# Kernel optimization log

Hardware: AMD Instinct MI355X
Metric: run time of the kernel (lower is better)

## Reference

```python
"""One inference step of a hybrid chunk-causal streaming encoder (YOCO-style dual path), DEPTH layers.
CHUNK = 64 frames; a frame reads its own chunk and everything earlier.

Layers 0..N_A_LAYERS-1 (mixer A):
  h += GatedDeltaNet(RMSNorm(h))   one combined input projection -> [q|k|v|z|beta|a],
         causal depthwise conv (width 4) + SiLU on q/k/v, L2-normalised q/k,
         per-v-head decay g = -exp(A_log) * softplus(a + dt_bias), beta = sigmoid,
         delta rule S_t = e^{g_t} S_{t-1} (I - beta_t k_t k_t^T) + beta_t k_t v_t^T, o_t = S_t^T q_t
         (exact per-token recurrence evaluated in 64-frame blocks, WY form),
         gated RMSNorm (RMSNorm(o) * silu(z)), output projection.
  h += ConvFFN(RMSNorm(h))         up-projection to [gate|value], causal depthwise conv width 3
         (+bias), silu(gate) * value, down-projection.
Shared K/V (once, after the last A layer incl. its ConvFFN): RMSNorm(h, kv_norm) @ w_kv ->
  K (B, L, 2*DIFF_HEADS, DIFF_HEAD_DIM), V (B, L, DIFF_HEADS, 2*DIFF_HEAD_DIM).
Layers N_A_LAYERS..DEPTH-1 (mixer B):
  h += DiffAttn(RMSNorm(h))        own query projection, two softmax maps per head over the shared
         K/V with T5 relative-position bias (32 buckets, one table shared by all layers) and the
         block-causal chunk mask, (A1 - lambda A2) V, per-head RMSNorm * (1 - lambda_init), out proj.
  h += ConvFFN(RMSNorm(h))
y = RMSNorm(h, final_norm)

Inputs:
  x_prompt        (BATCH, SEQ, D_MODEL)          positions 0..SEQ-1, fresh streams
  x_sample        (DEC_BATCH, DEC_SEQ, D_MODEL)  positions PAST_LEN..PAST_LEN+DEC_SEQ-1
  state_gdn       (N_A_LAYERS, DEC_BATCH, GDN_V_HEADS, GDN_HEAD_K, GDN_HEAD_V)  delta-rule matrices
  state_gdn_conv  (N_A_LAYERS, DEC_BATCH, GDN_CONV-1, GDN_QKV_W)  last pre-conv q/k/v rows
  state_ffn_conv  (DEPTH, DEC_BATCH, FFN_CONV-1, 2*D_FF)          last up-projected rows
  cache_k         (DEC_BATCH, PAST_LEN, 2*DIFF_HEADS, DIFF_HEAD_DIM)  shared K rows
  cache_v         (DEC_BATCH, PAST_LEN, DIFF_HEADS, 2*DIFF_HEAD_DIM)  shared V rows
  then the weights.
Returns the tuple
  (y_prompt (BATCH, SEQ, D_MODEL), y_sample (DEC_BATCH, DEC_SEQ, D_MODEL),
   p_state_gdn (N_A_LAYERS, BATCH, GDN_V_HEADS, GDN_HEAD_K, GDN_HEAD_V),
   p_state_gdn_conv (N_A_LAYERS, BATCH, GDN_CONV-1, GDN_QKV_W),
   p_state_ffn_conv (DEPTH, BATCH, FFN_CONV-1, 2*D_FF),
   p_k (BATCH, SEQ, 2*DIFF_HEADS, DIFF_HEAD_DIM), p_v (BATCH, SEQ, DIFF_HEADS, 2*DIFF_HEAD_DIM),
   s_state_gdn (N_A_LAYERS, DEC_BATCH, ...), s_state_gdn_conv (N_A_LAYERS, DEC_BATCH, ...),
   s_state_ffn_conv (DEPTH, DEC_BATCH, ...),
   s_k (DEC_BATCH, DEC_SEQ, 2*DIFF_HEADS, DIFF_HEAD_DIM), s_v (DEC_BATCH, DEC_SEQ, DIFF_HEADS, 2*DIFF_HEAD_DIM))
"""
import math
import jax
import jax.numpy as jnp
from jax import lax

D_MODEL = 2048
BATCH = 2
SEQ = 8192
DEPTH = 2
DEC_BATCH = 16
DEC_SEQ = 16
PAST_LEN = 2048

CHUNK = 64
QBLOCK = 128
N_A_LAYERS = DEPTH // 2
N_B_LAYERS = DEPTH - N_A_LAYERS
GDN_HEAD_K = 128
GDN_HEAD_V = 128
GDN_K_HEADS = D_MODEL // 128
GDN_V_HEADS = 2 * GDN_K_HEADS
GDN_QK_W = GDN_K_HEADS * GDN_HEAD_K
GDN_V_W = GDN_V_HEADS * GDN_HEAD_V
GDN_QKV_W = 2 * GDN_QK_W + GDN_V_W
GDN_IN_W = GDN_QKV_W + GDN_V_W + 2 * GDN_V_HEADS
GDN_CONV = 4
DIFF_HEAD_DIM = 128
DIFF_HEADS = D_MODEL // 256
DIFF_QK_W = 2 * DIFF_HEADS * DIFF_HEAD_DIM
DIFF_V_W = DIFF_HEADS * 2 * DIFF_HEAD_DIM
DIFF_SUBLN_EPS = 1e-5
NUM_BUCKETS = 32
MAX_DISTANCE = 128
D_FF = 11 * D_MODEL // 4
FFN_CONV = 3
NORM_EPS = 1e-6
NEG_INF = -1e30


def _rmsnorm(x, g, eps=NORM_EPS):
    xf = x.astype(jnp.float32)
    y = xf * lax.rsqrt(jnp.mean(xf * xf, axis=-1, keepdims=True) + eps)
    return (y * g.astype(jnp.float32)).astype(x.dtype)


def _l2norm(x):
    return x * lax.rsqrt(jnp.sum(x * x, axis=-1, keepdims=True) + 1e-6)


def _causal_dwconv(x, w, buf):
    L = x.shape[1]
    width = w.shape[0]
    xp = jnp.concatenate([buf.astype(x.dtype), x], axis=1)
    y = xp[:, 0:L] * w[0]
    for i in range(1, width):
        y = y + xp[:, i:i + L] * w[i]
    return y, xp[:, xp.shape[1] - (width - 1):]


def _gated_delta_rule(q, k, v, g, beta, S0):
    B, L, H, DK = q.shape
    DV = v.shape[-1]
    c = min(CHUNK, L)
    n = L // c

    def blk(t):
        return jnp.moveaxis(t.reshape((B, n, c, H) + t.shape[3:]), 3, 2)

    q, k, v, g, beta = blk(q), blk(k), blk(v), blk(g), blk(beta)
    G = jnp.cumsum(g, axis=-1)
    idx = jnp.arange(c)
    incl = idx[:, None] >= idx[None, :]
    strict = idx[:, None] > idx[None, :]
    dec_incl = jnp.exp(jnp.where(incl, G[..., :, None] - G[..., None, :], -jnp.inf))
    dec_strict = jnp.where(strict, dec_incl, 0.0)
    A = beta[..., :, None] * jnp.einsum('bnhid,bnhjd->bnhij', k, k) * dec_strict
    eye = jnp.eye(c, dtype=jnp.float32)
    rhs = jnp.concatenate([beta[..., None] * v, (beta * jnp.exp(G))[..., None] * k], axis=-1)
    sol = lax.linalg.triangular_solve(A + eye, rhs, left_side=True, lower=True, unit_diagonal=True)
    u_v, w = sol[..., :DV], sol[..., DV:]
    P = jnp.einsum('bnhid,bnhjd->bnhij', q, k) * dec_incl
    q_g = q * jnp.exp(G)[..., None]
    k_d = k * jnp.exp(G[..., -1:] - G)[..., None]
    g_last = jnp.exp(G[..., -1])

    def step(S, xs):
        u_v_c, w_c, P_c, q_g_c, k_d_c, g_last_c = xs
        u = u_v_c - jnp.einsum('bhck,bhkv->bhcv', w_c, S)
        o = jnp.einsum('bhck,bhkv->bhcv', q_g_c, S) + jnp.einsum('bhij,bhjv->bhiv', P_c, u)
        S = g_last_c[..., None, None] * S + jnp.einsum('bhck,bhcv->bhkv', k_d_c, u)
        return S, o

    xs = tuple(jnp.moveaxis(t, 1, 0) for t in (u_v, w, P, q_g, k_d, g_last))
    S, o = lax.scan(step, S0, xs)
    o = jnp.transpose(o, (1, 0, 3, 2, 4)).reshape(B, L, H, DV)
    return o, S


def _gdn_mixer(xn, S0, conv_buf, w_in, w_conv, a_log, dt_bias, out_norm, w_out):
    B, L, _ = xn.shape
    proj = xn @ w_in
    o0 = GDN_QKV_W
    o1 = o0 + GDN_V_W
    o2 = o1 + GDN_V_HEADS
    qkv, z, b, a = proj[..., :o0], proj[..., o0:o1], proj[..., o1:o2], proj[..., o2:]
    qkv, new_buf = _causal_dwconv(qkv, w_conv, conv_buf)
    qkv = jax.nn.silu(qkv).astype(jnp.float32)
    rep = GDN_V_HEADS // GDN_K_HEADS
    q = _l2norm(qkv[..., :GDN_QK_W].reshape(B, L, GDN_K_HEADS, GDN_HEAD_K)) * (GDN_HEAD_K ** -0.5)
    k = _l2norm(qkv[..., GDN_QK_W:2 * GDN_QK_W].reshape(B, L, GDN_K_HEADS, GDN_HEAD_K))
    q = jnp.repeat(q, rep, axis=2)
    k = jnp.repeat(k, rep, axis=2)
    v = qkv[..., 2 * GDN_QK_W:].reshape(B, L, GDN_V_HEADS, GDN_HEAD_V)
    beta = jax.nn.sigmoid(b.astype(jnp.float32))
    g = -jnp.exp(a_log.astype(jnp.float32)) * jax.nn.softplus(a.astype(jnp.float32) + dt_bias.astype(jnp.float32))
    o, S = _gated_delta_rule(q, k, v, g, beta, S0.astype(jnp.float32))
    o = _rmsnorm(o, out_norm) * jax.nn.silu(z.astype(jnp.float32)).reshape(B, L, GDN_V_HEADS, GDN_HEAD_V)
    y = o.reshape(B, L, GDN_V_W).astype(xn.dtype) @ w_out
    return y, S.astype(xn.dtype), new_buf


def _conv_ffn(xn, buf, w_up, w_conv, b_conv, w_down):
    u, new_buf = _causal_dwconv(xn @ w_up, w_conv, buf)
    u = u + b_conv
    gate, val = u[..., :D_FF], u[..., D_FF:]
    return (jax.nn.silu(gate) * val) @ w_down, new_buf


def _t5_bucket(rel):
    half = NUM_BUCKETS // 2
    exact = half // 2
    n = jnp.abs(rel)
    large = exact + (jnp.log(jnp.maximum(n, 1).astype(jnp.float32) / exact)
                     / math.log(MAX_DISTANCE / exact) * (half - exact)).astype(jnp.int32)
    large = jnp.minimum(large, half - 1)
    return jnp.where(rel > 0, half, 0) + jnp.where(n < exact, n, large)


def _diff_core(q, k, v, q_pos, k_pos, rel_bias, lam):
    logits = jnp.einsum('bqhmd,bkhmd->bhmqk', q, k, preferred_element_type=jnp.float32) * (DIFF_HEAD_DIM ** -0.5)
    bias = rel_bias[_t5_bucket(k_pos[None, :] - q_pos[:, None])].astype(jnp.float32)
    bias = jnp.transpose(bias, (2, 0, 1))[None, :, None]
    visible = (k_pos[None, :] // CHUNK) <= (q_pos[:, None] // CHUNK)
    p = jax.nn.softmax(jnp.where(visible, logits + bias, NEG_INF), axis=-1)
    wts = p[:, :, 0] - lam * p[:, :, 1]
    return jnp.einsum('bhqk,bkhe->bqhe', wts.astype(v.dtype), v)


def _attend_blocks(q, k, v, q_pos, k_pos, rel_bias, lam):
    B, L = q.shape[:2]
    nb = L // QBLOCK
    qb = jnp.swapaxes(q.reshape((B, nb, QBLOCK) + q.shape[2:]), 0, 1)
    pb = q_pos.reshape(nb, QBLOCK)
    ob = lax.map(lambda t: _diff_core(t[0], k, v, t[1], k_pos, rel_bias, lam), (qb, pb))
    return jnp.swapaxes(ob, 0, 1).reshape((B, L) + ob.shape[3:])


def _diff_mixer(xn, k_all, v_all, q_pos, k_pos, w_q, lq1, lk1, lq2, lk2, sub_norm, w_o, rel_bias, lam_init, sweep):
    B, L, _ = xn.shape
    q = (xn @ w_q).reshape(B, L, DIFF_HEADS, 2, DIFF_HEAD_DIM)
    k = k_all.reshape(B, k_all.shape[1], DIFF_HEADS, 2, DIFF_HEAD_DIM)
    f32 = jnp.float32
    lam = (jnp.exp(jnp.sum(lq1.astype(f32) * lk1.astype(f32)))
           - jnp.exp(jnp.sum(lq2.astype(f32) * lk2.astype(f32))) + lam_init)
    if sweep:
        o = _attend_blocks(q, k, v_all, q_pos, k_pos, rel_bias, lam)
    else:
        o = _diff_core(q, k, v_all, q_pos, k_pos, rel_bias, lam)
    o = _rmsnorm(o, sub_norm, eps=DIFF_SUBLN_EPS) * (1.0 - lam_init)
    return o.reshape(B, L, DIFF_V_W) @ w_o


def _trunk(x, pos0, st_gdn, st_gdn_conv, st_ffn_conv, cache_k, cache_v, p):
    B, L, _ = x.shape
    fresh = cache_k is None
    q_pos = pos0 + jnp.arange(L, dtype=jnp.int32)
    new_S, new_gconv, new_fconv = [], [], []
    k_sh = None
    v_sh = None
    h = x
    for layer in range(DEPTH):
        if layer < N_A_LAYERS:
            i = layer
            S0 = jnp.zeros((B, GDN_V_HEADS, GDN_HEAD_K, GDN_HEAD_V), x.dtype) if fresh else st_gdn[i]
            cb = jnp.zeros((B, GDN_CONV - 1, GDN_QKV_W), x.dtype) if fresh else st_gdn_conv[i]
            o, S, cb_new = _gdn_mixer(_rmsnorm(h, p['a_norm'][i]), S0, cb, p['a_w_in'][i], p['a_w_conv'][i],
                                      p['a_log'][i], p['a_dt_bias'][i], p['a_out_norm'][i], p['a_w_out'][i])
            h = h + o
            new_S.append(S)
            new_gconv.append(cb_new)
        else:
            j = layer - N_A_LAYERS
            lam_init = 0.8 - 0.6 * math.exp(-0.3 * layer)
            if fresh:
                k_all, v_all, k_pos = k_sh, v_sh, q_pos
            else:
                k_all = jnp.concatenate([cache_k, k_sh], axis=1)
                v_all = jnp.concatenate([cache_v, v_sh], axis=1)
                k_pos = jnp.arange(cache_k.shape[1] + L, dtype=jnp.int32)
            o = _diff_mixer(_rmsnorm(h, p['b_norm'][j]), k_all, v_all, q_pos, k_pos, p['b_w_q'][j],
                            p['b_lam_q1'][j], p['b_lam_k1'][j], p['b_lam_q2'][j], p['b_lam_k2'][j],
                            p['b_sub_norm'][j], p['b_w_o'][j], p['rel_bias'], lam_init, fresh)
            h = h + o
        fb = jnp.zeros((B, FFN_CONV - 1, 2 * D_FF), x.dtype) if fresh else st_ffn_conv[layer]
        o, fb_new = _conv_ffn(_rmsnorm(h, p['f_norm'][layer]), fb, p['f_w_up'][layer], p['f_w_conv'][layer],
                              p['f_b_conv'][layer], p['f_w_down'][layer])
        h = h + o
        new_fconv.append(fb_new)
        if layer == N_A_LAYERS - 1:
            kv = _rmsnorm(h, p['kv_norm']) @ p['w_kv']
            k_sh = kv[..., :DIFF_QK_W].reshape(B, L, 2 * DIFF_HEADS, DIFF_HEAD_DIM)
            v_sh = kv[..., DIFF_QK_W:].reshape(B, L, DIFF_HEADS, 2 * DIFF_HEAD_DIM)
    y = _rmsnorm(h, p['final_norm'])
    return y, jnp.stack(new_S), jnp.stack(new_gconv), jnp.stack(new_fconv), k_sh, v_sh


def setup_inputs(seed: int = 0) -> dict:
    key = jax.random.key(seed)
    ks = iter(list(jax.random.split(key, 48)))
    f32 = jnp.float32

    def nrm(shape, scale):
        return scale * jax.random.normal(next(ks), shape, f32)

    def gain(shape):
        return 1.0 + 0.01 * jax.random.normal(next(ks), shape, f32)

    dt = jnp.exp(jax.random.uniform(next(ks), (N_A_LAYERS, GDN_V_HEADS), f32,
                                    minval=math.log(1e-3), maxval=math.log(0.1)))
    return {
        'x_prompt': nrm((BATCH, SEQ, D_MODEL), 1.0),
        'x_sample': nrm((DEC_BATCH, DEC_SEQ, D_MODEL), 1.0),
        'state_gdn': nrm((N_A_LAYERS, DEC_BATCH, GDN_V_HEADS, GDN_HEAD_K, GDN_HEAD_V), 0.1),
        'state_gdn_conv': nrm((N_A_LAYERS, DEC_BATCH, GDN_CONV - 1, GDN_QKV_W), 1.0),
        'state_ffn_conv': nrm((DEPTH, DEC_BATCH, FFN_CONV - 1, 2 * D_FF), 1.0),
        'cache_k': nrm((DEC_BATCH, PAST_LEN, 2 * DIFF_HEADS, DIFF_HEAD_DIM), 1.0),
        'cache_v': nrm((DEC_BATCH, PAST_LEN, DIFF_HEADS, 2 * DIFF_HEAD_DIM), 1.0),
        'a_norm': gain((N_A_LAYERS, D_MODEL)),
        'a_w_in': nrm((N_A_LAYERS, D_MODEL, GDN_IN_W), D_MODEL ** -0.5),
        'a_w_conv': nrm((N_A_LAYERS, GDN_CONV, GDN_QKV_W), 0.5),
        'a_log': jnp.log(jax.random.uniform(next(ks), (N_A_LAYERS, GDN_V_HEADS), f32, minval=1.0, maxval=16.0)),
        'a_dt_bias': dt + jnp.log(-jnp.expm1(-dt)),
        'a_out_norm': gain((N_A_LAYERS, GDN_HEAD_V)),
        'a_w_out': nrm((N_A_LAYERS, GDN_V_W, D_MODEL), GDN_V_W ** -0.5),
        'kv_norm': gain((D_MODEL,)),
        'w_kv': nrm((D_MODEL, DIFF_QK_W + DIFF_V_W), D_MODEL ** -0.5),
        'b_norm': gain((N_B_LAYERS, D_MODEL)),
        'b_w_q': nrm((N_B_LAYERS, D_MODEL, DIFF_QK_W), D_MODEL ** -0.5),
        'b_lam_q1': nrm((N_B_LAYERS, DIFF_HEAD_DIM), 0.1),
        'b_lam_k1': nrm((N_B_LAYERS, DIFF_HEAD_DIM), 0.1),
        'b_lam_q2': nrm((N_B_LAYERS, DIFF_HEAD_DIM), 0.1),
        'b_lam_k2': nrm((N_B_LAYERS, DIFF_HEAD_DIM), 0.1),
        'b_sub_norm': gain((N_B_LAYERS, 2 * DIFF_HEAD_DIM)),
        'b_w_o': nrm((N_B_LAYERS, DIFF_V_W, D_MODEL), DIFF_V_W ** -0.5),
        'rel_bias': nrm((NUM_BUCKETS, DIFF_HEADS), 0.5),
        'f_norm': gain((DEPTH, D_MODEL)),
        'f_w_up': nrm((DEPTH, D_MODEL, 2 * D_FF), D_MODEL ** -0.5),
        'f_w_conv': nrm((DEPTH, FFN_CONV, 2 * D_FF), FFN_CONV ** -0.5),
        'f_b_conv': nrm((DEPTH, 2 * D_FF), 0.02),
        'f_w_down': nrm((DEPTH, D_FF, D_MODEL), D_FF ** -0.5),
        'final_norm': gain((D_MODEL,)),
    }


def reference(x_prompt, x_sample, state_gdn, state_gdn_conv, state_ffn_conv, cache_k, cache_v,
              a_norm, a_w_in, a_w_conv, a_log, a_dt_bias, a_out_norm, a_w_out,
              kv_norm, w_kv, b_norm, b_w_q, b_lam_q1, b_lam_k1, b_lam_q2, b_lam_k2, b_sub_norm, b_w_o,
              rel_bias, f_norm, f_w_up, f_w_conv, f_b_conv, f_w_down, final_norm):
    p = {
        'a_norm': a_norm, 'a_w_in': a_w_in, 'a_w_conv': a_w_conv, 'a_log': a_log,
        'a_dt_bias': a_dt_bias, 'a_out_norm': a_out_norm, 'a_w_out': a_w_out,
        'kv_norm': kv_norm, 'w_kv': w_kv,
        'b_norm': b_norm, 'b_w_q': b_w_q, 'b_lam_q1': b_lam_q1, 'b_lam_k1': b_lam_k1,
        'b_lam_q2': b_lam_q2, 'b_lam_k2': b_lam_k2, 'b_sub_norm': b_sub_norm, 'b_w_o': b_w_o,
        'rel_bias': rel_bias,
        'f_norm': f_norm, 'f_w_up': f_w_up, 'f_w_conv': f_w_conv, 'f_b_conv': f_b_conv,
        'f_w_down': f_w_down, 'final_norm': final_norm,
    }
    y_prompt, p_gdn, p_gdn_conv, p_ffn_conv, p_k, p_v = _trunk(
        x_prompt, 0, None, None, None, None, None, p)
    y_sample, s_gdn, s_gdn_conv, s_ffn_conv, s_k, s_v = _trunk(
        x_sample, cache_k.shape[1], state_gdn, state_gdn_conv, state_ffn_conv, cache_k, cache_v, p)
    return (y_prompt, y_sample, p_gdn, p_gdn_conv, p_ffn_conv, p_k, p_v,
            s_gdn, s_gdn_conv, s_ffn_conv, s_k, s_v)
```

## Files before the change

kernel.hip:

```cpp
#include <hip/hip_runtime.h>
#include <cstdio>
#include <cstdint>

constexpr int DM = 2048;
constexpr int SEQ = 8192, NB = 2, MP = NB * SEQ;
constexpr int DECB = 16, DECS = 16, MS = DECB * DECS;
constexpr int PAST = 2048;
constexpr int M = MP + MS;
constexpr int QKVW = 8192, VW = 4096, INW = 12352, INWP = 12544;
constexpr int DFF = 5632, UPW = 11264;
constexpr int NITEM_P = NB * 128 * 32, NITEM = NITEM_P + DECB * 32;
constexpr size_t O_Y = 0, O_PGDN = 34078720, O_PGC = 35127296, O_PFC = 35176448, O_PK = 35266560, O_PV = 68820992,
                 O_SGDN = 102375424, O_SGC = 110764032, O_SFC = 111157248, O_SK = 111878144, O_SV = 112402432, O_END = 112926720;
namespace pg8 {
#define PG8_LAS __attribute__((address_space(3)))
typedef unsigned short bf16_t;
typedef short bf16x8 __attribute__((ext_vector_type(8)));
typedef float f32x4 __attribute__((ext_vector_type(4)));
typedef unsigned u32x4 __attribute__((ext_vector_type(4)));
constexpr int BM = 256, BK = 64, HALF = 128, HTB = HALF * BK * 2  , STAGE_BYTES = 8 * HTB, NXCD = 8, WGM = 8;

__host__ __device__ __forceinline__ int lds_byte(int r, int c) { const int st = (r >> 4) * 2 + (c >> 5), rr = r & 15, cc = c & 31, ob = rr * 64 + cc * 2; return st * 1024 + (ob ^ (((ob >> 9) & 1) << 5)); }
__host__ __device__ __forceinline__ void stage_rc(int b, int& R, int& C) { const int st = b / 1024, sb = b % 1024, swz = sb ^ (((sb >> 9) & 1) << 5); R = (st >> 1) * 16 + swz / 64; C = (st & 1) * 32 + (swz % 64) / 2; }
__host__ __device__ __forceinline__ int perm32(int rho) { const int n = rho >> 4, i = rho & 15; return 8 * (i >> 2) + 4 * n + (i & 3); }

struct Unit { int pm, pn; };
struct Gemm { const bf16_t* A; const bf16_t* Bt; int M, N, K; };

struct StaticOrder {
    int nM, nN, nwg, G, c;
    __host__ __device__ void init(int M, int N, int G_, int c_) { nM = M / BM; nN = N / BM; nwg = nM * nN; G = G_; c = c_; }
    __host__ __device__ bool next(int i, Unit& u) const {
        const long L = (long)i * G + c; if (L >= nwg) return false;
        int wgid = (int)L; { const int q = nwg / NXCD, r = nwg % NXCD, xcd = wgid % NXCD, off = wgid / NXCD; wgid = (xcd < r ? xcd * (q + 1) : r * (q + 1) + (xcd - r) * q) + off; }
        const int nig = WGM * nN, gid = wgid / nig, fm = gid * WGM, gsz = (nM - fm) < WGM ? (nM - fm) : WGM;
        u.pm = fm + ((wgid % nig) % gsz); u.pn = (wgid % nig) / gsz; return true;
    }
    __device__ __forceinline__ void a_ready(const Unit&) const {}
    __device__ __forceinline__ void done(const Unit&) const {}
};

typedef float f32x2 __attribute__((ext_vector_type(2)));
typedef __bf16 bf16v2 __attribute__((ext_vector_type(2)));
typedef unsigned u32x2 __attribute__((ext_vector_type(2)));
__device__ __forceinline__ unsigned cvt_pk_bf16(float lo, float hi) { const f32x2 v = {lo, hi}; return __builtin_bit_cast(unsigned, __builtin_convertvector(v, bf16v2)); }

__device__ __forceinline__ void row_rstd(const float* ssq, int row0, int fq, float (&rs)[2][4]) {
#pragma unroll
    for (int ai = 0; ai < 2; ++ai)
#pragma unroll
        for (int m = 0; m < 4; ++m) {
            const float* p = ssq + (size_t)(row0 + ai * HALF + m * 16) * 32 + fq * 8;
            const f32x4 a = *(const f32x4*)p, b = *(const f32x4*)(p + 4);
            float s = ((a[0] + a[1]) + (a[2] + a[3])) + ((b[0] + b[1]) + (b[2] + b[3]));
            s += __shfl_xor(s, 16); s += __shfl_xor(s, 32);
            rs[ai][m] = rsqrtf(s * (1.0f / 2048.0f) + 1e-6f);
        }
}
struct EpiBf {
    static constexpr bool PERM = true, AFTER_DRAIN = false;
    const float* ssq; bf16_t* O0; int ld0, nc0; bf16_t* O1; int ld1, nc1; float* F2; int ld2, nc2;
    __device__ __forceinline__ void operator()(const f32x4 (&acc)[2][2][4][2], const Unit& u, int wr, int wc, int fr, int fq) const {
        const int row0 = u.pm * BM + wr * 64 + fr; const int colt = u.pn * BM;
        float rs[2][4]; row_rstd(ssq, row0, fq, rs);
        if (colt < nc0 + nc1) {
            bf16_t* base; int ld;
            if (colt < nc0) { base = O0 + colt; ld = ld0; } else { base = O1 + (colt - nc0); ld = ld1; }
            const int col0 = wc * 32 + 8 * fq;
#pragma unroll
            for (int ai = 0; ai < 2; ++ai)
#pragma unroll
                for (int m = 0; m < 4; ++m) { bf16_t* rowp = base + (size_t)(row0 + ai * HALF + m * 16) * ld + col0; const float r = rs[ai][m];
#pragma unroll
                    for (int bj = 0; bj < 2; ++bj) { const f32x4 v0 = acc[ai][bj][m][0] * r, v1 = acc[ai][bj][m][1] * r;
                        u32x4 w; w.x = cvt_pk_bf16(v0[0], v0[1]); w.y = cvt_pk_bf16(v0[2], v0[3]); w.z = cvt_pk_bf16(v1[0], v1[1]); w.w = cvt_pk_bf16(v1[2], v1[3]);
                        *(u32x4*)(rowp + bj * HALF) = w; } }
        } else if (colt == nc0 + nc1 && F2 != nullptr && wc * 32 < nc2) {
#pragma unroll
            for (int ai = 0; ai < 2; ++ai)
#pragma unroll
                for (int m = 0; m < 4; ++m) { float* rowp = F2 + (size_t)(row0 + ai * HALF + m * 16) * ld2 + wc * 32 + 8 * fq; const float r = rs[ai][m];
                    *(f32x4*)(rowp) = acc[ai][0][m][0] * r; *(f32x4*)(rowp + 4) = acc[ai][0][m][1] * r; }
        }
    }
};
struct EpiRes {
    static constexpr bool PERM = false, AFTER_DRAIN = false;
    const float* base0; const float* base1; float* out; bf16_t* hb; float* ssq;
    __device__ __forceinline__ void operator()(const f32x4 (&acc)[2][2][4][2], const Unit& u, int wr, int wc, int fr, int fq) const {
        const int row0 = u.pm * BM + wr * 64 + fr, col0 = u.pn * BM + wc * 32 + 4 * fq;
        const float* bs = (u.pm * BM < MP) ? base0 : base1;
#pragma unroll
        for (int ai = 0; ai < 2; ++ai)
#pragma unroll
            for (int m = 0; m < 4; ++m) { const size_t off = (size_t)(row0 + ai * HALF + m * 16) * DM + col0; float ss = 0.f;
#pragma unroll
                for (int bj = 0; bj < 2; ++bj)
#pragma unroll
                    for (int n = 0; n < 2; ++n) { const size_t o2 = off + bj * HALF + n * 16; const f32x4 o = *(const f32x4*)(bs + o2) + acc[ai][bj][m][n];
                        *(f32x4*)(out + o2) = o; ss += (o[0] * o[0] + o[1] * o[1]) + (o[2] * o[2] + o[3] * o[3]);
                        if (hb) { u32x2 w; w.x = cvt_pk_bf16(o[0], o[1]); w.y = cvt_pk_bf16(o[2], o[3]); *(u32x2*)(hb + o2) = w; } }
                ss += __shfl_xor(ss, 16); ss += __shfl_xor(ss, 32);
                if (fq == 0) ssq[(size_t)(row0 + ai * HALF + m * 16) * 32 + u.pn * 4 + wc] = ss; }
    }
};
struct EpiKVQ {
    static constexpr bool PERM = false, AFTER_DRAIN = false;
    const float* ssq; float* dout; bf16_t* KB; size_t kvq_stride;
    __device__ __forceinline__ void operator()(const f32x4 (&acc)[2][2][4][2], const Unit& u, int wr, int wc, int fr, int fq) const {
        const int row0 = u.pm * BM + wr * 64 + fr; const int colt = u.pn * BM, which = colt >> 11, cb = (colt & 2047) + wc * 32 + 4 * fq;
        float rs[2][4]; row_rstd(ssq, row0, fq, rs);
        bf16_t* bb = KB + (size_t)which * kvq_stride;
        float* fo = nullptr;
        if (which < 2) fo = (u.pm * BM < MP) ? dout + O_PK + (size_t)which * (O_PV - O_PK) : dout + O_SK + (size_t)which * (O_SV - O_SK) - (size_t)MP * DM;
#pragma unroll
        for (int ai = 0; ai < 2; ++ai)
#pragma unroll
            for (int m = 0; m < 4; ++m) { const size_t off = (size_t)(row0 + ai * HALF + m * 16) * DM + cb; const float r = rs[ai][m];
#pragma unroll
                for (int bj = 0; bj < 2; ++bj)
#pragma unroll
                    for (int n = 0; n < 2; ++n) { const size_t o2 = off + bj * HALF + n * 16; const f32x4 o = acc[ai][bj][m][n] * r;
                        if (fo) *(f32x4*)(fo + o2) = o;
                        u32x2 w; w.x = cvt_pk_bf16(o[0], o[1]); w.y = cvt_pk_bf16(o[2], o[3]); *(u32x2*)(bb + o2) = w; } }
    }
};

template <class Epi, class Sched, bool ALIGN_EPI = false, bool SP2 = false>
__device__ __forceinline__ void gemm_phase(PG8_LAS unsigned char* lds, const Gemm g, const Sched& S, const Epi& E) {
    const int tid = threadIdx.x, wid = __builtin_amdgcn_readfirstlane(tid >> 6), lane = tid & 63, wr = wid >> 2, wc = wid & 3, fr = lane & 15, fq = lane >> 4;
    const int K = g.K, nt = K / BK;
    unsigned voffA[2], voffB[2];
#pragma unroll
    for (int i = 0; i < 2; ++i) { int R, C; stage_rc(tid * 16 + i * 8192, R, C); const int Rb = Epi::PERM ? ((R & ~31) + perm32(R & 31)) : R;
        voffA[i] = (unsigned)(R * K + C) * 2u; voffB[i] = (unsigned)(Rb * K + C) * 2u; }
    const size_t kstep = (size_t)(BK * 2);
    const size_t hstep = (size_t)HALF * K * 2;
    const size_t tstep = 2 * hstep;
    const unsigned ldsw = (unsigned)wid * 1024u;
    const int aoff = lds_byte(wr * 64 + fr, fq * 8), boff = lds_byte(wc * 32 + fr, fq * 8);
#define PG8_SA(b, h) (((b) * 2 + (h)) * HTB)
#define PG8_SB(b, h) ((4 + (b) * 2 + (h)) * HTB)
#define PG8_STAGE(bufoff, gbase, voff) do { _Pragma("unroll") for (int _i = 0; _i < 2; ++_i) \
        __builtin_amdgcn_global_load_lds((const unsigned*)((const char*)(gbase) + (voff)[_i]), (PG8_LAS unsigned*)(lds + (bufoff) + ldsw + _i * 8192), 16, 0, 0); } while (0)
#define PG8_LDA(dst, b, h) do { _Pragma("unroll") for (int m = 0; m < 4; ++m) _Pragma("unroll") for (int k = 0; k < 2; ++k) dst[m][k] = *(const PG8_LAS bf16x8*)(lds + PG8_SA(b, h) + aoff + m * 2048 + k * 1024); } while (0)
#define PG8_LDB(dst, b, h) do { _Pragma("unroll") for (int n = 0; n < 2; ++n) _Pragma("unroll") for (int k = 0; k < 2; ++k) dst[n][k] = *(const PG8_LAS bf16x8*)(lds + PG8_SB(b, h) + boff + n * 2048 + k * 1024); } while (0)
#define PG8_MMA(ai, bj, At, Bt) do { __builtin_amdgcn_s_setprio(1); _Pragma("unroll") for (int m = 0; m < 4; ++m) _Pragma("unroll") for (int n = 0; n < 2; ++n) _Pragma("unroll") for (int k = 0; k < 2; ++k) \
        acc[ai][bj][m][n] = __builtin_amdgcn_mfma_f32_16x16x32_bf16(Bt[n][k], At[m][k], acc[ai][bj][m][n], 0, 0, 0); __builtin_amdgcn_s_setprio(0); } while (0)
#define PG8_WAIT_V(n) asm volatile("s_waitcnt vmcnt(" #n ")" ::: "memory")
#define PG8_WAIT_L(n) asm volatile("s_waitcnt lgkmcnt(" #n ")" ::: "memory")
#define PG8_BAR __builtin_amdgcn_s_barrier()
#define PG8_SCHED __builtin_amdgcn_sched_barrier(0)
    Unit cur, nxt; int ui = 0;
    if (!S.next(0, cur)) return;
    f32x4 acc[2][2][4][2];
#pragma unroll
    for (int a = 0; a < 2; ++a)
#pragma unroll
        for (int b = 0; b < 2; ++b)
#pragma unroll
            for (int m = 0; m < 4; ++m)
#pragma unroll
                for (int n = 0; n < 2; ++n) acc[a][b][m][n] = (f32x4){0.f, 0.f, 0.f, 0.f};
    bf16x8 At[4][2], B0[2][2], B1[2][2];
    const char* cA = (const char*)g.A + (size_t)cur.pm * tstep; const char* cB = (const char*)g.Bt + (size_t)cur.pn * tstep;
    S.a_ready(cur);
    if constexpr (SP2) {
        PG8_STAGE(PG8_SB(0, 0), cB, voffB); PG8_STAGE(PG8_SB(0, 1), cB + hstep, voffB); PG8_STAGE(PG8_SA(0, 0), cA, voffA); PG8_STAGE(PG8_SA(0, 1), cA + hstep, voffA);
        if (wr == 1) PG8_BAR;
        PG8_WAIT_V(2); PG8_BAR;
        PG8_STAGE(PG8_SB(1, 0), cB + kstep, voffB); PG8_STAGE(PG8_SA(1, 0), cA + kstep, voffA); PG8_STAGE(PG8_SB(1, 1), cB + hstep + kstep, voffB);
        PG8_WAIT_V(6); PG8_BAR;
    } else {
        PG8_STAGE(PG8_SB(0, 0), cB, voffB); PG8_STAGE(PG8_SA(0, 0), cA, voffA); PG8_STAGE(PG8_SB(0, 1), cB + hstep, voffB); PG8_STAGE(PG8_SA(0, 1), cA + hstep, voffA);
        if (wr == 1) PG8_BAR;
        PG8_WAIT_V(4); PG8_BAR;
        PG8_STAGE(PG8_SB(1, 0), cB + kstep, voffB); PG8_STAGE(PG8_SA(1, 0), cA + kstep, voffA); PG8_STAGE(PG8_SB(1, 1), cB + hstep + kstep, voffB);
        PG8_WAIT_V(6); PG8_BAR;
    }
    for (;;) {
        const bool has_next = S.next(ui + 1, nxt);
        const char* nA = has_next ? (const char*)g.A + (size_t)nxt.pm * tstep : cA; const char* nB = has_next ? (const char*)g.Bt + (size_t)nxt.pn * tstep : cB;
        for (int t = 0; t < nt; t += 2) {
            const bool last = (t == nt - 2);
            const char* a1 = cA + (size_t)(t + 1) * kstep;
            const char* a2 = last ? nA : cA + (size_t)(t + 2) * kstep; const char* b2 = last ? nB : cB + (size_t)(t + 2) * kstep;
            const char* a3 = a2 + kstep; const char* b3 = b2 + kstep;
            if (last && has_next) S.a_ready(nxt);
            if constexpr (SP2) {
            PG8_LDB(B0, 0, 0); PG8_LDB(B1, 0, 1); PG8_SCHED; PG8_LDA(At, 0, 0); PG8_STAGE(PG8_SA(1, 1), a1 + hstep, voffA);
            PG8_WAIT_V(8); PG8_WAIT_L(0); PG8_BAR; PG8_MMA(0, 0, At, B0); PG8_MMA(0, 1, At, B1); PG8_BAR; PG8_SCHED;
            PG8_LDA(At, 0, 1); PG8_STAGE(PG8_SB(0, 0), b2, voffB); PG8_STAGE(PG8_SB(0, 1), b2 + hstep, voffB); PG8_STAGE(PG8_SA(0, 0), a2, voffA);
            PG8_WAIT_V(8); PG8_WAIT_L(0); PG8_BAR; PG8_MMA(1, 0, At, B0); PG8_MMA(1, 1, At, B1); PG8_BAR; PG8_SCHED;
            PG8_LDB(B0, 1, 0); PG8_LDB(B1, 1, 1); PG8_SCHED; PG8_LDA(At, 1, 0); PG8_STAGE(PG8_SA(0, 1), a2 + hstep, voffA);
            PG8_WAIT_V(8); PG8_WAIT_L(0); PG8_BAR; PG8_MMA(0, 0, At, B0); PG8_MMA(0, 1, At, B1); PG8_BAR; PG8_SCHED;
            PG8_LDA(At, 1, 1); PG8_STAGE(PG8_SB(1, 0), b3, voffB); PG8_STAGE(PG8_SB(1, 1), b3 + hstep, voffB); PG8_STAGE(PG8_SA(1, 0), a3, voffA);
            PG8_WAIT_V(8); PG8_WAIT_L(0); PG8_BAR; PG8_MMA(1, 0, At, B0); PG8_MMA(1, 1, At, B1); PG8_BAR; PG8_SCHED;
            } else {
            PG8_LDB(B0, 0, 0); PG8_SCHED; PG8_LDA(At, 0, 0); PG8_STAGE(PG8_SA(1, 1), a1 + hstep, voffA);
            PG8_WAIT_L(8); PG8_BAR; PG8_WAIT_L(0); PG8_MMA(0, 0, At, B0); PG8_BAR; PG8_SCHED;
            PG8_LDB(B1, 0, 1); PG8_STAGE(PG8_SB(0, 0), b2, voffB);
            PG8_BAR; PG8_WAIT_L(0); PG8_MMA(0, 1, At, B1); PG8_BAR;
            PG8_LDA(At, 0, 1); PG8_STAGE(PG8_SA(0, 0), a2, voffA);
            PG8_BAR; PG8_WAIT_L(0); PG8_MMA(1, 0, At, B0); PG8_BAR; PG8_SCHED;
            PG8_STAGE(PG8_SB(0, 1), b2 + hstep, voffB);
            PG8_WAIT_V(6); PG8_BAR; PG8_MMA(1, 1, At, B1); PG8_BAR;
            PG8_LDB(B0, 1, 0); PG8_SCHED; PG8_LDA(At, 1, 0); PG8_STAGE(PG8_SA(0, 1), a2 + hstep, voffA);
            PG8_WAIT_L(8); PG8_BAR; PG8_WAIT_L(0); PG8_MMA(0, 0, At, B0); PG8_BAR; PG8_SCHED;
            PG8_LDB(B1, 1, 1); PG8_STAGE(PG8_SB(1, 0), b3, voffB);
            PG8_BAR; PG8_WAIT_L(0); PG8_MMA(0, 1, At, B1); PG8_BAR;
            PG8_LDA(At, 1, 1); PG8_STAGE(PG8_SA(1, 0), a3, voffA);
            PG8_BAR; PG8_WAIT_L(0); PG8_MMA(1, 0, At, B0); PG8_BAR; PG8_SCHED;
            PG8_STAGE(PG8_SB(1, 1), b3 + hstep, voffB);
            PG8_WAIT_V(6); PG8_BAR; PG8_MMA(1, 1, At, B1); PG8_BAR;
            }
        }
        if constexpr (ALIGN_EPI) { if (wr == 0) PG8_BAR; }
        if constexpr (!Epi::AFTER_DRAIN) { E(acc, cur, wr, wc, fr, fq); S.done(cur); }
        if (!has_next) break;
#pragma unroll
        for (int a = 0; a < 2; ++a)
#pragma unroll
            for (int b = 0; b < 2; ++b)
#pragma unroll
                for (int m = 0; m < 4; ++m)
#pragma unroll
                    for (int n = 0; n < 2; ++n) acc[a][b][m][n] = (f32x4){0.f, 0.f, 0.f, 0.f};
        cur = nxt; cA = nA; cB = nB; ++ui;
        if constexpr (ALIGN_EPI) { if (wr == 1) PG8_BAR; }
    }
    PG8_WAIT_V(0);
    if constexpr (!ALIGN_EPI) { if (wr == 0) PG8_BAR; }
    PG8_BAR;
    if constexpr (Epi::AFTER_DRAIN) { E.fused(acc, cur, wr, wc, fr, fq, lds, wid, lane); S.done(cur); }
#undef PG8_SA
#undef PG8_SB
#undef PG8_STAGE
#undef PG8_LDA
#undef PG8_LDB
#undef PG8_MMA
#undef PG8_WAIT_V
#undef PG8_WAIT_L
#undef PG8_BAR
#undef PG8_SCHED
}
}
#ifndef PG8_SP2
#define PG8_SP2 true
#endif
#ifndef PG8_ALIGN
#define PG8_ALIGN true
#endif

constexpr size_t MiB = 1u << 20;
constexpr size_t WS_CTL = 0, CTL_ZERO_BYTES = 1 * MiB;
constexpr size_t WS_SSQ = 1 * MiB, SSQ_STRIDE = 2359296;
constexpr size_t WS_BA = 13 * MiB;
constexpr size_t WS_EG = 18 * MiB, WS_DL = 21 * MiB, WS_GL = 24 * MiB;
constexpr size_t WS_WIN = 32 * MiB, WS_WOUT = 81 * MiB, WS_WUP0 = 97 * MiB, WS_WDN0 = 141 * MiB, WS_WKVQ = 163 * MiB, WS_WO = 187 * MiB, WS_WUP1 = 195 * MiB, WS_WDN1 = 239 * MiB;
constexpr size_t WS_HB = 261 * MiB;
constexpr size_t WS_RA = 326 * MiB;
constexpr size_t WS_QKV = WS_RA, WS_Z = WS_RA + 260 * MiB, WS_UP = WS_RA;
constexpr size_t WS_RB = 716 * MiB;
constexpr size_t WS_QN = WS_RB, WS_KN = WS_RB + 65 * MiB, WS_VV = WS_RB + 130 * MiB, WS_TP = WS_RB + 260 * MiB, WS_PP = WS_RB + 328 * MiB;
constexpr size_t WS_ACT = WS_RB;
constexpr size_t WS_KB = WS_RB, WS_VB = WS_RB + 65 * MiB, WS_QB = WS_RB + 130 * MiB, WS_ATT = WS_RB + 195 * MiB;
constexpr size_t WS_END = 1112 * MiB;
static_assert((size_t)M * 32 * 4 <= SSQ_STRIDE && WS_SSQ + 5 * SSQ_STRIDE <= WS_BA && WS_BA + (size_t)M * 64 * 4 <= WS_EG && WS_EG + (size_t)NITEM * 256 <= WS_DL && WS_DL + (size_t)NITEM * 256 <= WS_GL && WS_GL + NITEM * 4 <= WS_WIN, "small buffers");
static_assert(WS_WIN + (size_t)INWP * DM * 2 <= WS_WOUT && WS_WDN1 + (size_t)DM * DFF * 2 <= WS_HB && WS_HB + (size_t)M * DM * 2 <= WS_RA, "weights / HB");
static_assert(WS_QKV + (size_t)M * QKVW * 2 <= WS_Z && WS_Z + (size_t)M * VW * 2 <= WS_RB && WS_UP + (size_t)M * UPW * 2 <= WS_RB, "region A");
static_assert(WS_QN + (size_t)M * DM * 2 <= WS_KN && WS_KN + (size_t)M * DM * 2 <= WS_VV && WS_VV + (size_t)M * VW * 2 <= WS_TP && WS_TP + (size_t)NITEM * 8192 <= WS_PP && WS_PP + (size_t)NITEM * 8192 <= WS_END, "region B (gdn)");
static_assert(WS_ACT + (size_t)M * DFF * 2 <= WS_END && WS_ATT + (size_t)M * DM * 2 <= WS_END, "region B");
static_assert((size_t)M * VW * 2 <= (O_SGDN - O_PK) * 4, "ON scratch");
constexpr int CW_BAR = 4096;

constexpr int LDS_BYTES = 159744;
constexpr int LDSCTL_OFF = 158720;
constexpr int NWAVES = 8;

#define GAS __attribute__((address_space(1)))
#define LAS __attribute__((address_space(3)))
#define DI __device__ __forceinline__
typedef unsigned short bf16;
typedef unsigned v4u __attribute__((ext_vector_type(4)));
typedef unsigned v2u __attribute__((ext_vector_type(2)));
typedef float f32x4 __attribute__((ext_vector_type(4)));
typedef float f32x16 __attribute__((ext_vector_type(16)));
typedef short bf16x8 __attribute__((ext_vector_type(8)));
typedef short bf16x4 __attribute__((ext_vector_type(4)));
#define LDS_WAIT() asm volatile("s_waitcnt lgkmcnt(0)" ::: "memory")
#define VM_WAIT() asm volatile("s_waitcnt vmcnt(0)" ::: "memory")
#define MFMA32(a, b, c) __builtin_amdgcn_mfma_f32_32x32x16_bf16((a), (b), (c), 0, 0, 0)
DI unsigned pk2(float lo, float hi) { return pg8::cvt_pk_bf16(lo, hi); }
DI float bf2f(unsigned short b) { return __builtin_bit_cast(float, ((unsigned)b) << 16); }
DI float bflo(unsigned w) { return __builtin_bit_cast(float, w << 16); }
DI float bfhi(unsigned w) { return __builtin_bit_cast(float, w & 0xffff0000u); }
DI void unpack8(const v4u w, float (&f)[8]) { f[0] = bflo(w.x); f[1] = bfhi(w.x); f[2] = bflo(w.y); f[3] = bfhi(w.y); f[4] = bflo(w.z); f[5] = bfhi(w.z); f[6] = bflo(w.w); f[7] = bfhi(w.w); }
DI v4u pack8(const float (&f)[8]) { v4u w; w.x = pk2(f[0], f[1]); w.y = pk2(f[2], f[3]); w.z = pk2(f[4], f[5]); w.w = pk2(f[6], f[7]); return w; }
DI int crow(int r, int hi) { return (r & 3) + 8 * (r >> 2) + 4 * hi; }
DI float wave_sum(float v) {
#pragma unroll
    for (int o = 1; o < 64; o <<= 1) v += __shfl_xor(v, o);
    return v;
}
DI float siluf(float x) { return x / (1.0f + __expf(-x)); }

#define XB_TMO      128
#define XB_XCNT(j)  (256  + 64 * (j))
#define XB_XSUB(j)  (1280 + 64 * (j))
#define XB_XGEN(j)  (2304 + 64 * (j))
#define XB_TOP      3328
#define XB_TOPGEN   3392
#define XCD_BAR_WORDS 3456
#define XB_SPIN_CAP (1u << 18)

__device__ __forceinline__ unsigned xb_ld(unsigned* p)              { return __hip_atomic_load(p, __ATOMIC_RELAXED, __HIP_MEMORY_SCOPE_AGENT); }
__device__ __forceinline__ unsigned xb_add(unsigned* p, unsigned v) { return __hip_atomic_fetch_add(p, v, __ATOMIC_RELAXED, __HIP_MEMORY_SCOPE_AGENT); }
__device__ __forceinline__ unsigned xb_xcc_id() { return (unsigned)__builtin_amdgcn_s_getreg((3 << 11) | 20) & 0xFu; }
#define XB_SPIN(cond, bar) do { unsigned _sp = 0; while (cond) { __builtin_amdgcn_s_sleep(1); \
    if ((++_sp & 255u) == 0u) { if (xb_ld(&(bar)[XB_TMO])) break; if (_sp > XB_SPIN_CAP) { atomicAdd(&(bar)[XB_TMO], 1u); break; } } } } while (0)

struct XcdBarrier {
    unsigned* bar; unsigned x;
    volatile LAS unsigned* st;
};

__device__ __forceinline__ XcdBarrier xcd_barrier_post(unsigned* bar, volatile LAS unsigned* st) {
    XcdBarrier b; b.bar = bar; b.x = xb_xcc_id(); b.st = st;
    if (threadIdx.x == 0) (void)xb_add(&bar[XB_XCNT(b.x)], 1u);
    return b;
}
__device__ __forceinline__ void xcd_barrier_complete(unsigned* bar, unsigned x, unsigned& nloc, unsigned& nx) {
    const unsigned G = gridDim.x * gridDim.y * gridDim.z;
    unsigned sum, cnt, mine, sp = 0u;
    for (;;) {
        sum = 0u; cnt = 0u; mine = 0u;
#pragma unroll
        for (unsigned j = 0; j < 16; ++j) { const unsigned c = xb_ld(&bar[XB_XCNT(j)]); sum += c; cnt += (c > 0u) ? 1u : 0u; mine = (j == x) ? c : mine; }
        if (sum == G) break;
        __builtin_amdgcn_s_sleep(1);
        if ((++sp & 255u) == 0u) { if (xb_ld(&bar[XB_TMO])) break; if (sp > XB_SPIN_CAP) { atomicAdd(&bar[XB_TMO], 1u); break; } }
    }
    nloc = mine > 0u ? mine : 1u; nx = cnt > 0u ? cnt : 1u;
}

__device__ __forceinline__ void xcd_barrier(const XcdBarrier& b) {
    asm volatile("s_waitcnt vmcnt(0)" ::: "memory");
    __syncthreads();
    if (threadIdx.x == 0) {
        unsigned* bar = b.bar;
        __builtin_amdgcn_s_waitcnt(0);
        unsigned nloc = b.st[0], nx = b.st[1];
        if (nloc == 0u) { xcd_barrier_complete(bar, b.x, nloc, nx); b.st[0] = nloc; b.st[1] = nx; }
        const unsigned old = xb_add(&bar[XB_XSUB(b.x)], 1u);
        const unsigned gen = old / nloc;
        if (old + 1u == (gen + 1u) * nloc) {
            __builtin_amdgcn_fence(__ATOMIC_RELEASE, "agent");
            asm volatile("s_waitcnt vmcnt(0)" ::: "memory");
            const unsigned og = xb_add(&bar[XB_TOP], 1u);
            const unsigned tg = og / nx;
            if (og + 1u == (tg + 1u) * nx) xb_add(&bar[XB_TOPGEN], 1u);
            else XB_SPIN(xb_ld(&bar[XB_TOPGEN]) == tg, bar);
            __builtin_amdgcn_fence(__ATOMIC_ACQUIRE, "agent");
            xb_add(&bar[XB_XGEN(b.x)], 1u);
            asm volatile("s_waitcnt vmcnt(0)" ::: "memory");
        } else {
            XB_SPIN(xb_ld(&bar[XB_XGEN(b.x)]) == gen, bar);
            __builtin_amdgcn_fence(__ATOMIC_ACQUIRE, "agent");
            asm volatile("s_waitcnt vmcnt(0)" ::: "memory");
        }
    }
    __syncthreads();
}
struct Frame {
    LAS unsigned char* lds;
    volatile LAS unsigned* MISC;
    unsigned* ctl;
    int tid, lane, wave;
    int vcu, G;
    const float* const* in;
    float* out; unsigned char* ws;
};
enum { I_XP = 0, I_XS, I_SGDN, I_SGC, I_SFC, I_CK, I_CV, I_ANORM, I_AWIN, I_AWCONV, I_ALOG, I_ADT, I_AONORM, I_AWOUT, I_KVNORM, I_WKV, I_BNORM, I_BWQ,
       I_LQ1, I_LK1, I_LQ2, I_LK2, I_SUBN, I_BWO, I_RELB, I_FNORM, I_FWUP, I_FWCONV, I_FBCONV, I_FWDN, I_FINAL, N_IN };

DI void p0_transpose_item(const float* W, const float* gain, int K, int N, bf16* WT, int row_off, LAS float* scr, int item, int lane) {
    const int nblk = N / 32, kb = item / nblk, nb = item % nblk, k0 = 64 * kb, n0 = 32 * nb;
#pragma unroll 8
    for (int i = 0; i < 32; ++i) { const int kk = 2 * i + (lane >> 5); const float gk = gain ? gain[k0 + kk] : 1.0f; scr[kk * 33 + (lane & 31)] = W[(size_t)(k0 + kk) * N + n0 + (lane & 31)] * gk; }
    LDS_WAIT(); asm volatile("" ::: "memory");
    const int c = lane & 7;
#pragma unroll
    for (int j = 0; j < 4; ++j) { const int n = (lane >> 3) + 8 * j; const LAS float* s = scr + (8 * c) * 33 + n;
        v4u o; o.x = pk2(s[0 * 33], s[1 * 33]); o.y = pk2(s[2 * 33], s[3 * 33]); o.z = pk2(s[4 * 33], s[5 * 33]); o.w = pk2(s[6 * 33], s[7 * 33]);
        *(v4u*)(WT + (size_t)(row_off + n0 + n) * K + k0 + 8 * c) = o; }
    LDS_WAIT(); asm volatile("" ::: "memory");
}
DI void p0_prologue(Frame& F) {
    LAS float* scr = (LAS float*)(F.lds + F.wave * 16384);
    const int gw = F.vcu * NWAVES + F.wave, NGW = F.G * NWAVES, lane = F.lane;
    unsigned char* ws = F.ws;
    constexpr int I_IN = (DM / 64) * (INW / 32), I_OUT = (VW / 64) * (DM / 32), I_UP = (DM / 64) * (UPW / 32), I_DN = (DFF / 64) * (DM / 32), I_KV = (DM / 64) * (4096 / 32), I_Q = (DM / 64) * (DM / 32), I_O = I_Q;
    constexpr int NITEMS = I_IN + I_OUT + 2 * I_UP + 2 * I_DN + I_KV + I_Q + I_O;
    for (int it = gw; it < NITEMS; it += NGW) {
        int r = it;
        if (r < I_IN) { p0_transpose_item(F.in[I_AWIN], F.in[I_ANORM], DM, INW, (bf16*)(ws + WS_WIN), 0, scr, r, lane); continue; } r -= I_IN;
        if (r < I_OUT) { p0_transpose_item(F.in[I_AWOUT], nullptr, VW, DM, (bf16*)(ws + WS_WOUT), 0, scr, r, lane); continue; } r -= I_OUT;
        if (r < I_UP) { p0_transpose_item(F.in[I_FWUP], F.in[I_FNORM], DM, UPW, (bf16*)(ws + WS_WUP0), 0, scr, r, lane); continue; } r -= I_UP;
        if (r < I_UP) { p0_transpose_item(F.in[I_FWUP] + (size_t)DM * UPW, F.in[I_FNORM] + DM, DM, UPW, (bf16*)(ws + WS_WUP1), 0, scr, r, lane); continue; } r -= I_UP;
        if (r < I_DN) { p0_transpose_item(F.in[I_FWDN], nullptr, DFF, DM, (bf16*)(ws + WS_WDN0), 0, scr, r, lane); continue; } r -= I_DN;
        if (r < I_DN) { p0_transpose_item(F.in[I_FWDN] + (size_t)DFF * DM, nullptr, DFF, DM, (bf16*)(ws + WS_WDN1), 0, scr, r, lane); continue; } r -= I_DN;
        if (r < I_KV) { p0_transpose_item(F.in[I_WKV], F.in[I_KVNORM], DM, 4096, (bf16*)(ws + WS_WKVQ), 0, scr, r, lane); continue; } r -= I_KV;
        if (r < I_Q) { p0_transpose_item(F.in[I_BWQ], F.in[I_BNORM], DM, DM, (bf16*)(ws + WS_WKVQ), 4096, scr, r, lane); continue; } r -= I_Q;
        p0_transpose_item(F.in[I_BWO], nullptr, DM, DM, (bf16*)(ws + WS_WO), 0, scr, r, lane);
    }
    { v4u* z = (v4u*)(ws + WS_WIN + (size_t)INW * DM * 2); const int nz = (INWP - INW) * DM * 2 / 16; const v4u zero = {0u, 0u, 0u, 0u};
      for (int i = gw * 64 + lane; i < nz; i += NGW * 64) z[i] = zero; }
    float* ssq0 = (float*)(ws + WS_SSQ);
    for (int m = gw; m < M; m += NGW) {
        const float* xr = (m < MP) ? F.in[I_XP] + (size_t)m * DM : F.in[I_XS] + (size_t)(m - MP) * DM;
        const f32x4* x4 = (const f32x4*)xr + lane; v2u* o8 = (v2u*)((bf16*)(ws + WS_HB) + (size_t)m * DM) + lane;
        float s = 0.f;
#pragma unroll
        for (int j = 0; j < 8; ++j) { const f32x4 v = x4[64 * j]; s += (v[0] * v[0] + v[1] * v[1]) + (v[2] * v[2] + v[3] * v[3]); v2u w; w.x = pk2(v[0], v[1]); w.y = pk2(v[2], v[3]); o8[64 * j] = w; }
        s = wave_sum(s);
        if (lane < 32) ssq0[(size_t)m * 32 + lane] = (lane == 0) ? s : 0.f;
    }
}
DI void p_gdnconv(Frame& F) {
    const int gw = F.vcu * NWAVES + F.wave, NGW = F.G * NWAVES, lane = F.lane;
    const bf16* QKV = (const bf16*)(F.ws + WS_QKV);
    bf16* QN = (bf16*)(F.ws + WS_QN); bf16* KN = (bf16*)(F.ws + WS_KN); bf16* VV = (bf16*)(F.ws + WS_VV);
    const float* wconv = F.in[I_AWCONV];
    constexpr int NTB = MP / 16 + DECB;
    for (int it = gw; it < NTB * 16; it += NGW) {
        const int tb = it >> 4, cc = it & 15, c0 = cc * 512 + lane * 8;
        const bool samp = tb >= MP / 16; const int b = samp ? tb - MP / 16 : tb >> 9; const int t0 = samp ? 0 : (tb & 511) * 16;
        const size_t mbase = samp ? (size_t)MP + b * 16 : (size_t)b * SEQ; const int L = samp ? DECS : SEQ;
        float w[4][8];
#pragma unroll
        for (int i = 0; i < 4; ++i) { const f32x4 a = *(const f32x4*)(wconv + i * QKVW + c0), bq = *(const f32x4*)(wconv + i * QKVW + c0 + 4);
            w[i][0] = a[0]; w[i][1] = a[1]; w[i][2] = a[2]; w[i][3] = a[3]; w[i][4] = bq[0]; w[i][5] = bq[1]; w[i][6] = bq[2]; w[i][7] = bq[3]; }
        float h[3][8];
#pragma unroll
        for (int j = 0; j < 3; ++j) { const int t = t0 - 3 + j;
            if (t >= 0) { unpack8(*(const v4u*)(QKV + (mbase + t) * QKVW + c0), h[j]); }
            else if (samp) { const float* sp = F.in[I_SGC] + (size_t)(b * 3 + (t + 3)) * QKVW + c0; const f32x4 a = *(const f32x4*)sp, bq = *(const f32x4*)(sp + 4);
                h[j][0] = a[0]; h[j][1] = a[1]; h[j][2] = a[2]; h[j][3] = a[3]; h[j][4] = bq[0]; h[j][5] = bq[1]; h[j][6] = bq[2]; h[j][7] = bq[3]; }
            else {
#pragma unroll
                for (int e = 0; e < 8; ++e) h[j][e] = 0.f; } }
#pragma unroll 4
        for (int tt = 0; tt < 16; ++tt) {
            const int t = t0 + tt; const size_t m = mbase + t;
            float cur[8]; unpack8(*(const v4u*)(QKV + m * QKVW + c0), cur);
            float y[8]; float ss = 0.f;
#pragma unroll
            for (int e = 0; e < 8; ++e) { const float a = h[0][e] * w[0][e] + h[1][e] * w[1][e] + h[2][e] * w[2][e] + cur[e] * w[3][e]; y[e] = siluf(a); ss += y[e] * y[e]; }
            if (cc < 8) {
                ss += __shfl_xor(ss, 1); ss += __shfl_xor(ss, 2); ss += __shfl_xor(ss, 4); ss += __shfl_xor(ss, 8);
                const float sc = rsqrtf(ss + 1e-6f) * (cc < 4 ? 0.08838834764831845f : 1.0f);
#pragma unroll
                for (int e = 0; e < 8; ++e) y[e] *= sc;
                bf16* dst = (cc < 4) ? QN + m * DM + c0 : KN + m * DM + (c0 - 2048);
                *(v4u*)dst = pack8(y);
            } else { *(v4u*)(VV + m * VW + (c0 - 4096)) = pack8(y); }
            if (t >= L - 3) {
                float* so = F.out + (samp ? O_SGC : O_PGC) + (size_t)(b * 3 + (t - (L - 3))) * QKVW + c0;
                *(f32x4*)so = (f32x4){cur[0], cur[1], cur[2], cur[3]}; *(f32x4*)(so + 4) = (f32x4){cur[4], cur[5], cur[6], cur[7]}; }
#pragma unroll
            for (int e = 0; e < 8; ++e) { h[0][e] = h[1][e]; h[1][e] = h[2][e]; h[2][e] = cur[e]; }
        }
    }
}
DI void p_prep(Frame& F) {
    const int gw = F.vcu * NWAVES + F.wave, NGW = F.G * NWAVES;
    LAS float* Al = (LAS float*)(F.lds + F.wave * 16384);
    const bf16* QN = (const bf16*)(F.ws + WS_QN); const bf16* KN = (const bf16*)(F.ws + WS_KN);
    const float* BA = (const float*)(F.ws + WS_BA);
    bf16* TP = (bf16*)(F.ws + WS_TP); bf16* PP = (bf16*)(F.ws + WS_PP);
    float* EG = (float*)(F.ws + WS_EG); float* DL = (float*)(F.ws + WS_DL); float* GL = (float*)(F.ws + WS_GL);
    for (int it = gw; it < NITEM; it += NGW) {
        int lane = F.lane; asm volatile("" : "+v"(lane));
        const int c = lane & 31, hh = lane >> 5;
        int h, nv; size_t m0;
        if (it < NITEM_P) { h = it & 31; const int bn = it >> 5; m0 = (size_t)(bn >> 7) * SEQ + (size_t)(bn & 127) * 64; nv = 64; }
        else { const int r = it - NITEM_P; h = r & 31; m0 = (size_t)MP + (size_t)(r >> 5) * 16; nv = 16; }
        const int kh = h >> 1;
        float gt = 0.f, bt = 0.f;
        if (lane < nv) { const float bb = BA[(m0 + lane) * 64 + h], aa = BA[(m0 + lane) * 64 + 32 + h];
            bt = 1.0f / (1.0f + __expf(-bb));
            const float xx = aa + F.in[I_ADT][h]; const float sp = fmaxf(xx, 0.f) + log1pf(__expf(-fabsf(xx)));
            gt = -__expf(F.in[I_ALOG][h]) * sp; }
        float G = gt;
#pragma unroll
        for (int o = 1; o < 64; o <<= 1) { const float y = __shfl_up(G, o); if (lane >= o) G += y; }
        const float Glast = __shfl(G, 63);
        bf16x8 kf[2][8];
#pragma unroll
        for (int ti = 0; ti < 2; ++ti)
#pragma unroll
            for (int s = 0; s < 8; ++s) { const int row = 32 * ti + c;
                kf[ti][s] = (row < nv) ? *(const bf16x8*)(KN + (m0 + row) * DM + kh * 128 + 16 * s + 8 * hh) : (bf16x8){0, 0, 0, 0, 0, 0, 0, 0}; }
        {
            f32x16 t00 = {}, t10 = {}, t11 = {};
#pragma unroll
            for (int s = 0; s < 8; ++s) { t00 = MFMA32(kf[0][s], kf[0][s], t00); t10 = MFMA32(kf[1][s], kf[0][s], t10); t11 = MFMA32(kf[1][s], kf[1][s], t11); }
#pragma unroll
            for (int i = 0; i < 16; ++i) {
                const int r0 = crow(i, hh), r1 = 32 + r0;
                const float G0 = __shfl(G, r0), G1 = __shfl(G, r1), b0 = __shfl(bt, r0), b1 = __shfl(bt, r1);
                const float Gc0 = __shfl(G, c), Gc1 = __shfl(G, 32 + c);
                Al[r0 * 64 + c] = (r0 > c) ? b0 * t00[i] * __expf(G0 - Gc0) : 0.f;
                Al[r1 * 64 + c] = b1 * t10[i] * __expf(G1 - Gc0);
                Al[r1 * 64 + 32 + c] = (r0 > c) ? b1 * t11[i] * __expf(G1 - Gc1) : 0.f;
            }
        }
        asm volatile("" ::: "memory");
        {
            bf16x8 qf[2][8];
#pragma unroll
            for (int ti = 0; ti < 2; ++ti)
#pragma unroll
                for (int s = 0; s < 8; ++s) { const int row = 32 * ti + c;
                    qf[ti][s] = (row < nv) ? *(const bf16x8*)(QN + (m0 + row) * DM + kh * 128 + 16 * s + 8 * hh) : (bf16x8){0, 0, 0, 0, 0, 0, 0, 0}; }
            f32x16 t00 = {}, t10 = {}, t11 = {};
#pragma unroll
            for (int s = 0; s < 8; ++s) { t00 = MFMA32(qf[0][s], kf[0][s], t00); t10 = MFMA32(qf[1][s], kf[0][s], t10); t11 = MFMA32(qf[1][s], kf[1][s], t11); }
            bf16* pp = PP + (size_t)it * 4096;
#pragma unroll
            for (int i = 0; i < 16; ++i) {
                const int r0 = crow(i, hh), r1 = 32 + r0;
                const float G0 = __shfl(G, r0), G1 = __shfl(G, r1);
                const float Gc0 = __shfl(G, c), Gc1 = __shfl(G, 32 + c);
                const float v00 = (r0 >= c) ? t00[i] * __expf(G0 - Gc0) : 0.f;
                const float v10 = t10[i] * __expf(G1 - Gc0);
                const float v11 = (r0 >= c) ? t11[i] * __expf(G1 - Gc1) : 0.f;
                pp[r0 * 64 + c] = (bf16)(pk2(v00, 0.f) & 0xffffu); pp[r0 * 64 + 32 + c] = 0;
                pp[r1 * 64 + c] = (bf16)(pk2(v10, 0.f) & 0xffffu); pp[r1 * 64 + 32 + c] = (bf16)(pk2(v11, 0.f) & 0xffffu);
            }
        }
        LDS_WAIT(); asm volatile("" ::: "memory");
        float T[64];
#pragma unroll
        for (int i = 0; i < 64; ++i) {
            float a = (lane == i) ? 1.0f : 0.f;
#pragma unroll
            for (int j = 0; j < i; ++j) a -= Al[i * 64 + j] * T[j];
            T[i] = a;
            asm volatile("" ::: "memory");
        }
        bf16* tp = TP + (size_t)it * 4096;
#pragma unroll
        for (int i = 0; i < 64; ++i) tp[i * 64 + lane] = (bf16)(pk2(T[i] * bt, 0.f) & 0xffffu);
        EG[(size_t)it * 64 + lane] = __expf(G); DL[(size_t)it * 64 + lane] = __expf(Glast - G);
        if (lane == 0) GL[it] = __expf(Glast);
        LDS_WAIT(); asm volatile("" ::: "memory");
    }
}
constexpr int SC_K = 0, SC_KDT = 17408, SC_Q = 35840, SC_RT = 53248, SC_TP = 71680, SC_P = 80896, SC_ST = 90112, SC_UT = 124928, SC_EG = 143360, SC_DL = 143616, SC_OS = SC_Q;
constexpr int LDK = 272, LDT = 144;
DI f32x16 mma_rows(f32x16 acc, const LAS unsigned char* arow, const LAS unsigned char* brow, int ksteps) {
    for (int s = 0; s < ksteps; ++s) acc = MFMA32(*(const LAS bf16x8*)(arow + 32 * s), *(const LAS bf16x8*)(brow + 32 * s), acc);
    return acc;
}
DI void scan_chain(Frame& F, const bool samp, const int b, const int h) {
    const int tid = F.tid, w = F.wave, lane = F.lane, c = lane & 31, hh = lane >> 5;
    LAS unsigned char* lds = F.lds;
    const bf16* QN = (const bf16*)(F.ws + WS_QN); const bf16* KN = (const bf16*)(F.ws + WS_KN); const bf16* VV = (const bf16*)(F.ws + WS_VV);
    const bf16* TP = (const bf16*)(F.ws + WS_TP); const bf16* PP = (const bf16*)(F.ws + WS_PP); const bf16* Z = (const bf16*)(F.ws + WS_Z);
    const float* EG = (const float*)(F.ws + WS_EG); const float* DL = (const float*)(F.ws + WS_DL); const float* GL = (const float*)(F.ws + WS_GL);
    bf16* ON = (bf16*)(F.out + O_PK);
    const int nsteps = samp ? 1 : 128, nv = samp ? 16 : 64, kh = h >> 1;
    const int dvt = w & 3, dk0 = (w >> 2) * 2;
    const int tt = w & 1, dt = w >> 1;
    f32x16 S[2];
#pragma unroll
    for (int q = 0; q < 2; ++q)
#pragma unroll
        for (int i = 0; i < 16; ++i) S[q][i] = samp ? F.in[I_SGDN][((size_t)(b * 32 + h) * 128 + 32 * (dk0 + q) + crow(i, hh)) * 128 + 32 * dvt + c] : 0.f;
    __syncthreads();
#define WRITE_ST() do { _Pragma("unroll") for (int q = 0; q < 2; ++q) _Pragma("unroll") for (int g4 = 0; g4 < 4; ++g4) { v2u pw; pw.x = pk2(S[q][4 * g4], S[q][4 * g4 + 1]); pw.y = pk2(S[q][4 * g4 + 2], S[q][4 * g4 + 3]); \
        *(LAS v2u*)(lds + SC_ST + (32 * dvt + c) * LDK + (32 * (dk0 + q) + 8 * g4 + 4 * hh) * 2) = pw; } } while (0)
    WRITE_ST();
    for (int n = 0; n < nsteps; ++n) {
        const int item = samp ? NITEM_P + b * 32 + h : (b * 128 + n) * 32 + h;
        const size_t m0 = samp ? (size_t)MP + b * 16 : (size_t)b * SEQ + (size_t)n * 64;
#pragma unroll
        for (int p2 = 0; p2 < 2; ++p2) { const int p = tid + 512 * p2, row = p >> 4, cc = p & 15;
            v4u kv = {0u, 0u, 0u, 0u}, qv = {0u, 0u, 0u, 0u}; float dl = 0.f;
            if (row < nv) { kv = *(const v4u*)(KN + (m0 + row) * DM + kh * 128 + cc * 8); qv = *(const v4u*)(QN + (m0 + row) * DM + kh * 128 + cc * 8); dl = DL[(size_t)item * 64 + row]; }
            *(LAS v4u*)(lds + SC_K + row * LDK + cc * 16) = kv; *(LAS v4u*)(lds + SC_Q + row * LDK + cc * 16) = qv;
            float kf[8]; unpack8(kv, kf);
#pragma unroll
            for (int e = 0; e < 8; ++e) *(LAS bf16*)(lds + SC_KDT + (cc * 8 + e) * LDT + row * 2) = (bf16)(pk2(kf[e] * dl, 0.f) & 0xffffu); }
        { const int row = tid >> 3, cc = tid & 7;
          *(LAS v4u*)(lds + SC_TP + row * LDT + cc * 16) = *(const v4u*)(TP + (size_t)item * 4096 + row * 64 + cc * 8);
          *(LAS v4u*)(lds + SC_P + row * LDT + cc * 16) = *(const v4u*)(PP + (size_t)item * 4096 + row * 64 + cc * 8); }
        if (tid < 64) *(LAS float*)(lds + SC_EG + tid * 4) = EG[(size_t)item * 64 + tid];
        const float gl = GL[item];
        __syncthreads();
        f32x16 ks = {}, qs = {};
        ks = mma_rows(ks, lds + SC_K + (32 * tt + c) * LDK + 16 * hh, lds + SC_ST + (32 * dt + c) * LDK + 16 * hh, 8);
        qs = mma_rows(qs, lds + SC_Q + (32 * tt + c) * LDK + 16 * hh, lds + SC_ST + (32 * dt + c) * LDK + 16 * hh, 8);
        float eg[16];
#pragma unroll
        for (int i = 0; i < 16; ++i) eg[i] = *(const LAS float*)(lds + SC_EG + (32 * tt + crow(i, hh)) * 4);
#pragma unroll
        for (int g4 = 0; g4 < 4; ++g4) { float r[4];
#pragma unroll
            for (int j = 0; j < 4; ++j) { const int i = 4 * g4 + j, tok = 32 * tt + crow(i, hh);
                const float vv = (tok < nv) ? bf2f(VV[(m0 + tok) * VW + h * 128 + 32 * dt + c]) : 0.f; r[j] = vv - eg[i] * ks[i]; }
            v2u pw; pw.x = pk2(r[0], r[1]); pw.y = pk2(r[2], r[3]);
            *(LAS v2u*)(lds + SC_RT + (32 * dt + c) * LDT + (32 * tt + 8 * g4 + 4 * hh) * 2) = pw; }
        __syncthreads();
        f32x16 u = {};
        u = mma_rows(u, lds + SC_TP + (32 * tt + c) * LDT + 16 * hh, lds + SC_RT + (32 * dt + c) * LDT + 16 * hh, 4);
#pragma unroll
        for (int g4 = 0; g4 < 4; ++g4) { v2u pw; pw.x = pk2(u[4 * g4], u[4 * g4 + 1]); pw.y = pk2(u[4 * g4 + 2], u[4 * g4 + 3]);
            *(LAS v2u*)(lds + SC_UT + (32 * dt + c) * LDT + (32 * tt + 8 * g4 + 4 * hh) * 2) = pw; }
        __syncthreads();
        f32x16 pu = {};
        pu = mma_rows(pu, lds + SC_P + (32 * tt + c) * LDT + 16 * hh, lds + SC_UT + (32 * dt + c) * LDT + 16 * hh, 4);
#pragma unroll
        for (int i = 0; i < 16; ++i) *(LAS float*)(lds + SC_OS + ((32 * tt + crow(i, hh)) * 132 + 32 * dt + c) * 4) = eg[i] * qs[i] + pu[i];
#pragma unroll
        for (int q = 0; q < 2; ++q) {
#pragma unroll
            for (int i = 0; i < 16; ++i) S[q][i] *= gl;
            S[q] = mma_rows(S[q], lds + SC_KDT + (32 * (dk0 + q) + c) * LDT + 16 * hh, lds + SC_UT + (32 * dvt + c) * LDT + 16 * hh, 4);
        }
        WRITE_ST();
        __syncthreads();
        { const int tok = tid >> 3, j8 = tid & 7; float ov[16]; float ss = 0.f;
#pragma unroll
          for (int e4 = 0; e4 < 4; ++e4) { const f32x4 x = *(const LAS f32x4*)(lds + SC_OS + (tok * 132 + j8 * 16 + e4 * 4) * 4); ov[4 * e4] = x[0]; ov[4 * e4 + 1] = x[1]; ov[4 * e4 + 2] = x[2]; ov[4 * e4 + 3] = x[3];
              ss += (x[0] * x[0] + x[1] * x[1]) + (x[2] * x[2] + x[3] * x[3]); }
          ss += __shfl_xor(ss, 1); ss += __shfl_xor(ss, 2); ss += __shfl_xor(ss, 4);
          const float rstd = rsqrtf(ss * (1.0f / 128.0f) + 1e-6f);
          if (tok < nv) { const size_t zo = (m0 + tok) * VW + h * 128 + j8 * 16; float zf[16];
              unpack8(*(const v4u*)(Z + zo), *(float(*)[8])&zf[0]); unpack8(*(const v4u*)(Z + zo + 8), *(float(*)[8])&zf[8]);
              float res[16];
#pragma unroll
              for (int e = 0; e < 16; ++e) res[e] = ov[e] * rstd * F.in[I_AONORM][j8 * 16 + e] * siluf(zf[e]);
              *(v4u*)(ON + zo) = pack8(*(float(*)[8])&res[0]); *(v4u*)(ON + zo + 8) = pack8(*(float(*)[8])&res[8]); } }
        __syncthreads();
    }
    float* so = F.out + (samp ? O_SGDN : O_PGDN) + (size_t)(b * 32 + h) * 16384;
#pragma unroll
    for (int q = 0; q < 2; ++q)
#pragma unroll
        for (int i = 0; i < 16; ++i) so[(32 * (dk0 + q) + crow(i, hh)) * 128 + 32 * dvt + c] = S[q][i];
#undef WRITE_ST
}
DI void p_scan(Frame& F) {
    const int nW = F.G, bx = blockIdx.x;
    for (int ch = bx; ch < NB * 32; ch += nW) scan_chain(F, false, ch >> 5, ch & 31);
    int start, stride;
    if (nW > NB * 32) { start = bx - NB * 32; stride = nW - NB * 32; } else { start = bx; stride = nW; }
    if (start >= 0) for (int ch = start; ch < DECB * 32; ch += stride) scan_chain(F, true, ch >> 5, ch & 31);
}
DI void p_ffnconv(Frame& F, const int layer) {
    const int gw = F.vcu * NWAVES + F.wave, NGW = F.G * NWAVES, lane = F.lane;
    const bf16* UP = (const bf16*)(F.ws + WS_UP); bf16* ACT = (bf16*)(F.ws + WS_ACT);
    const float* wconv = F.in[I_FWCONV] + (size_t)layer * 3 * UPW; const float* bconv = F.in[I_FBCONV] + (size_t)layer * UPW;
    constexpr int NTB = MP / 16 + DECB, NCC = DFF / 512;
    for (int it = gw; it < NTB * NCC; it += NGW) {
        const int tb = it / NCC, cc = it - tb * NCC, c0 = cc * 512 + lane * 8;
        const bool samp = tb >= MP / 16; const int b = samp ? tb - MP / 16 : tb >> 9; const int t0 = samp ? 0 : (tb & 511) * 16;
        const size_t mbase = samp ? (size_t)MP + b * 16 : (size_t)b * SEQ; const int L = samp ? DECS : SEQ;
        float wg[3][8], wv[3][8], bg[8], bv[8];
#pragma unroll
        for (int i = 0; i < 3; ++i)
#pragma unroll
            for (int e = 0; e < 8; ++e) { wg[i][e] = wconv[i * UPW + c0 + e]; wv[i][e] = wconv[i * UPW + DFF + c0 + e]; }
#pragma unroll
        for (int e = 0; e < 8; ++e) { bg[e] = bconv[c0 + e]; bv[e] = bconv[DFF + c0 + e]; }
        float hg[2][8], hv[2][8];
#pragma unroll
        for (int j = 0; j < 2; ++j) { const int t = t0 - 2 + j;
            if (t >= 0) { unpack8(*(const v4u*)(UP + (mbase + t) * UPW + c0), hg[j]); unpack8(*(const v4u*)(UP + (mbase + t) * UPW + DFF + c0), hv[j]); }
            else if (samp) { const float* sp = F.in[I_SFC] + ((size_t)(layer * DECB + b) * 2 + (t + 2)) * UPW + c0;
#pragma unroll
                for (int e = 0; e < 8; ++e) { hg[j][e] = sp[e]; hv[j][e] = sp[DFF + e]; } }
            else {
#pragma unroll
                for (int e = 0; e < 8; ++e) { hg[j][e] = 0.f; hv[j][e] = 0.f; } } }
#pragma unroll 4
        for (int tt = 0; tt < 16; ++tt) {
            const int t = t0 + tt; const size_t m = mbase + t;
            float cg[8], cv[8]; unpack8(*(const v4u*)(UP + m * UPW + c0), cg); unpack8(*(const v4u*)(UP + m * UPW + DFF + c0), cv);
            float y[8];
#pragma unroll
            for (int e = 0; e < 8; ++e) { const float g = hg[0][e] * wg[0][e] + hg[1][e] * wg[1][e] + cg[e] * wg[2][e] + bg[e];
                const float v = hv[0][e] * wv[0][e] + hv[1][e] * wv[1][e] + cv[e] * wv[2][e] + bv[e]; y[e] = siluf(g) * v; }
            *(v4u*)(ACT + m * DFF + c0) = pack8(y);
            if (t >= L - 2) {
                float* so = F.out + (samp ? O_SFC + ((size_t)(layer * DECB + b) * 2 + (t - (L - 2))) * UPW : O_PFC + ((size_t)(layer * NB + b) * 2 + (t - (L - 2))) * UPW) + c0;
#pragma unroll
                for (int e = 0; e < 8; ++e) { so[e] = cg[e]; so[DFF + e] = cv[e]; } }
#pragma unroll
            for (int e = 0; e < 8; ++e) { hg[0][e] = hg[1][e]; hg[1][e] = cg[e]; hv[0][e] = hv[1][e]; hv[1][e] = cv[e]; }
        }
    }
}
DI void p_final(Frame& F) {
    const int gw = F.vcu * NWAVES + F.wave, NGW = F.G * NWAVES, lane = F.lane;
    const float* ssq = (const float*)(F.ws + WS_SSQ + 4 * SSQ_STRIDE); const float* gain = F.in[I_FINAL];
    for (int m = gw; m < M; m += NGW) {
        float s = (lane < 32) ? ssq[(size_t)m * 32 + lane] : 0.f; s = wave_sum(s);
        const float rstd = rsqrtf(s * (1.0f / 2048.0f) + 1e-6f);
        f32x4* y4 = (f32x4*)(F.out + (size_t)m * DM) + lane; const f32x4* g4 = (const f32x4*)gain + lane;
#pragma unroll
        for (int j = 0; j < 8; ++j) { const f32x4 v = y4[64 * j]; y4[64 * j] = v * rstd * g4[64 * j]; }
    }
}
constexpr int AT_K0 = 0, AT_K1 = 17408, AT_VT = 34816, AT_BT = 71680;
constexpr float ATT_C = 0.08838834764831845f * 1.4426950408889634f;
constexpr float LAM_INIT = 0.35550906759718507f;
struct AttnUnit { int samp, b, h, nq, qpos0, nkeys; size_t mq0; };
DI int t5_bucket(int rel) { const int n = rel < 0 ? -rel : rel; int v; if (n < 8) v = n; else { v = 2 + (31 - __builtin_clz((unsigned)(n * n))); v = v > 15 ? 15 : v; } return (rel > 0 ? 16 : 0) + v; }
DI void attn_stage(Frame& F, const AttnUnit& U, const int kt, const bool withV, const int dvh) {
    int tid = F.tid; asm volatile("" : "+v"(tid));
    LAS unsigned char* lds = F.lds;
    const bf16* KB = (const bf16*)(F.ws + WS_KB); const bf16* VB = (const bf16*)(F.ws + WS_VB);
#pragma unroll
    for (int p4 = 0; p4 < 4; ++p4) {
        const int p = tid + 512 * p4, mm = p >> 10, key = (p >> 4) & 63, cc = p & 15, kg = kt * 64 + key;
        v4u kv = {0u, 0u, 0u, 0u};
        if (kg < U.nkeys) {
            if (!U.samp) kv = *(const v4u*)(KB + ((size_t)U.b * SEQ + kg) * DM + (2 * U.h + mm) * 128 + cc * 8);
            else if (kg >= PAST) kv = *(const v4u*)(KB + ((size_t)MP + U.b * 16 + (kg - PAST)) * DM + (2 * U.h + mm) * 128 + cc * 8);
            else { const float* sp = F.in[I_CK] + (((size_t)U.b * PAST + kg) * 16 + 2 * U.h + mm) * 128 + cc * 8; const f32x4 a = *(const f32x4*)sp, bq = *(const f32x4*)(sp + 4);
                kv.x = pk2(a[0], a[1]); kv.y = pk2(a[2], a[3]); kv.z = pk2(bq[0], bq[1]); kv.w = pk2(bq[2], bq[3]); }
        }
        *(LAS v4u*)(lds + (mm ? AT_K1 : AT_K0) + key * LDK + cc * 16) = kv;
    }
    if (withV) {
#pragma unroll
        for (int p4 = 0; p4 < 2; ++p4) {
            const int p = tid + 512 * p4, key = p & 63, cc = p >> 6, kg = kt * 64 + key, dv0 = dvh * 128 + cc * 8;
            float vf[8];
#pragma unroll
            for (int e = 0; e < 8; ++e) vf[e] = 0.f;
            if (kg < U.nkeys) {
                if (!U.samp) unpack8(*(const v4u*)(VB + ((size_t)U.b * SEQ + kg) * DM + U.h * 256 + dv0), vf);
                else if (kg >= PAST) unpack8(*(const v4u*)(VB + ((size_t)MP + U.b * 16 + (kg - PAST)) * DM + U.h * 256 + dv0), vf);
                else { const float* sp = F.in[I_CV] + (((size_t)U.b * PAST + kg) * 8 + U.h) * 256 + dv0; const f32x4 a = *(const f32x4*)sp, bq = *(const f32x4*)(sp + 4);
                    vf[0] = a[0]; vf[1] = a[1]; vf[2] = a[2]; vf[3] = a[3]; vf[4] = bq[0]; vf[5] = bq[1]; vf[6] = bq[2]; vf[7] = bq[3]; }
            }
#pragma unroll
            for (int e = 0; e < 8; ++e) *(LAS bf16*)(lds + AT_VT + (cc * 8 + e) * LDT + key * 2) = (bf16)(pk2(vf[e], 0.f) & 0xffffu);
        }
    }
}
DI void attn_scores1(Frame& F, const AttnUnit& U, const bf16x8 (&qfm)[8], const int koff, const int kt, const int half, const int qpos_lane, const bool far, f32x16& t1, const int c, const int hh) {
    LAS unsigned char* lds = F.lds;
    f32x16 a1 = {};
#pragma unroll
    for (int s = 0; s < 8; ++s) a1 = MFMA32(*(const LAS bf16x8*)(lds + koff + (32 * half + c) * LDK + 32 * s + 16 * hh), qfm[s], a1);
    const LAS float* bt = (const LAS float*)(lds + AT_BT);
    if (far) { const float bc = bt[0];
#pragma unroll
        for (int i = 0; i < 16; ++i) t1[i] = a1[i] * ATT_C + bc;
    } else {
#pragma unroll
        for (int i = 0; i < 16; ++i) { const int kg = kt * 64 + 32 * half + crow(i, hh); int rel = kg - qpos_lane; rel = rel < -256 ? -256 : rel; rel = rel > 255 ? 255 : rel;
            const float bc = bt[rel + 256]; t1[i] = (kg < U.nkeys) ? a1[i] * ATT_C + bc : -1e30f; }
    }
}
DI void attn_unit(Frame& F, const AttnUnit& U, const float lam) {
    const int tid = F.tid, w = F.wave, lane = F.lane, c = lane & 31, hh = lane >> 5;
    LAS unsigned char* lds = F.lds;
    const bf16* QB = (const bf16*)(F.ws + WS_QB); bf16* ATT = (bf16*)(F.ws + WS_ATT);
    __syncthreads();
    { const int rel = tid - 256; *(LAS float*)(lds + AT_BT + tid * 4) = F.in[I_RELB][t5_bucket(rel) * 8 + U.h] * 1.4426950408889634f; }
    const bool active = 32 * w < U.nq;
    const int qrow = 32 * w + c, qpos_lane = U.qpos0 + qrow, qchunk = (U.qpos0 + 32 * w) >> 6;
    bf16x8 qf[2][8];
#pragma unroll
    for (int mm = 0; mm < 2; ++mm)
#pragma unroll
        for (int s = 0; s < 8; ++s) qf[mm][s] = (qrow < U.nq) ? *(const bf16x8*)(QB + (U.mq0 + qrow) * DM + (2 * U.h + mm) * 128 + 16 * s + 8 * hh) : (bf16x8){0, 0, 0, 0, 0, 0, 0, 0};
    const int ntiles = (U.nkeys + 63) >> 6;
    float m1 = -1e30f, m2 = -1e30f, l1 = 0.f, l2 = 0.f;
    for (int kt = 0; kt < ntiles; ++kt) {
        __syncthreads();
        attn_stage(F, U, kt, false, 0);
        __syncthreads();
        if (active && kt <= qchunk) {
            const bool far = (kt * 64 + 63 - (U.qpos0 + 32 * w)) <= -91 && (kt * 64 + 63 < U.nkeys);
            int lv = lane; asm volatile("" : "+v"(lv)); const int c = lv & 31, hh = lv >> 5; const int qpos_lane = U.qpos0 + 32 * w + c;
#pragma unroll
            for (int half = 0; half < 2; ++half) {
                { f32x16 t1; attn_scores1(F, U, qf[0], AT_K0, kt, half, qpos_lane, far, t1, c, hh);
                  float x1 = t1[0];
#pragma unroll
                  for (int i = 1; i < 16; ++i) x1 = fmaxf(x1, t1[i]);
                  x1 = fmaxf(x1, __shfl_xor(x1, 32)); const float n1 = fmaxf(m1, x1); float s1 = 0.f;
#pragma unroll
                  for (int i = 0; i < 16; ++i) s1 += __builtin_amdgcn_exp2f(t1[i] - n1);
                  l1 = l1 * __builtin_amdgcn_exp2f(m1 - n1) + s1; m1 = n1; }
                { f32x16 t2; attn_scores1(F, U, qf[1], AT_K1, kt, half, qpos_lane, far, t2, c, hh);
                  float x2 = t2[0];
#pragma unroll
                  for (int i = 1; i < 16; ++i) x2 = fmaxf(x2, t2[i]);
                  x2 = fmaxf(x2, __shfl_xor(x2, 32)); const float n2 = fmaxf(m2, x2); float s2 = 0.f;
#pragma unroll
                  for (int i = 0; i < 16; ++i) s2 += __builtin_amdgcn_exp2f(t2[i] - n2);
                  l2 = l2 * __builtin_amdgcn_exp2f(m2 - n2) + s2; m2 = n2; }
            }
        }
    }
    l1 += __shfl_xor(l1, 32); l2 += __shfl_xor(l2, 32);
    const float il1 = 1.0f / l1, il2 = lam / l2;
    f32x16 O[4]; float sc[16];
    LAS float* ssl = (LAS float*)(lds + AT_BT + 2048) + w * 32;
    bf16* scr = (bf16*)(F.ws + WS_ATT);
#pragma unroll 1
    for (int dvh = 0; dvh < 2; ++dvh) {
#pragma unroll
        for (int d = 0; d < 4; ++d) O[d] = (f32x16){};
        for (int kt = 0; kt < ntiles; ++kt) {
            __syncthreads();
            attn_stage(F, U, kt, true, dvh);
            __syncthreads();
            if (active && kt <= qchunk) {
                const bool far = (kt * 64 + 63 - (U.qpos0 + 32 * w)) <= -91 && (kt * 64 + 63 < U.nkeys);
                int lv = lane; asm volatile("" : "+v"(lv)); const int c = lv & 31, hh = lv >> 5; const int qpos_lane = U.qpos0 + 32 * w + c;
#pragma unroll
                for (int half = 0; half < 2; ++half) {
                    float wv[16];
                    { f32x16 t1; attn_scores1(F, U, qf[0], AT_K0, kt, half, qpos_lane, far, t1, c, hh);
#pragma unroll
                      for (int i = 0; i < 16; ++i) wv[i] = __builtin_amdgcn_exp2f(t1[i] - m1) * il1; }
                    { f32x16 t2; attn_scores1(F, U, qf[1], AT_K1, kt, half, qpos_lane, far, t2, c, hh);
#pragma unroll
                      for (int i = 0; i < 16; ++i) wv[i] -= __builtin_amdgcn_exp2f(t2[i] - m2) * il2; }
#pragma unroll
                    for (int s2 = 0; s2 < 2; ++s2) {
                        v4u pw; pw.x = pk2(wv[8 * s2], wv[8 * s2 + 1]); pw.y = pk2(wv[8 * s2 + 2], wv[8 * s2 + 3]); pw.z = pk2(wv[8 * s2 + 4], wv[8 * s2 + 5]); pw.w = pk2(wv[8 * s2 + 6], wv[8 * s2 + 7]);
                        const bf16x8 wfrag = __builtin_bit_cast(bf16x8, pw);
                        const int key0 = 32 * half + 16 * s2 + 4 * hh;
#pragma unroll
                        for (int d = 0; d < 4; ++d) {
                            const LAS unsigned char* vp = lds + AT_VT + (32 * d + c) * LDT + key0 * 2;
                            const v2u lo = *(const LAS v2u*)vp, hi = *(const LAS v2u*)(vp + 16);
                            v4u vv; vv.x = lo.x; vv.y = lo.y; vv.z = hi.x; vv.w = hi.y;
                            O[d] = MFMA32(wfrag, __builtin_bit_cast(bf16x8, vv), O[d]);
                        }
                    }
                }
            }
        }
        if (active) {
#pragma unroll
            for (int i = 0; i < 16; ++i) { float a = 0.f;
#pragma unroll
                for (int d = 0; d < 4; ++d) a += O[d][i] * O[d][i];
                a += __shfl_xor(a, 1); a += __shfl_xor(a, 2); a += __shfl_xor(a, 4); a += __shfl_xor(a, 8); a += __shfl_xor(a, 16);
                if (dvh == 0) { if (c == 0) ssl[crow(i, hh)] = a; }
                else { LDS_WAIT(); sc[i] = rsqrtf((a + ssl[crow(i, hh)]) * (1.0f / 256.0f) + 1e-5f) * (1.0f - LAM_INIT); } }
            if (dvh == 0) {
                int lv = lane; asm volatile("" : "+v"(lv)); const int c = lv & 31, hh = lv >> 5;
#pragma unroll
                for (int d = 0; d < 4; ++d)
#pragma unroll
                    for (int i = 0; i < 16; ++i) { const int r = 32 * w + crow(i, hh);
                        if (r < U.nq) scr[(U.mq0 + r) * DM + U.h * 256 + 32 * d + c] = (bf16)(pk2(O[d][i], 0.f) & 0xffffu); }
            }
        }
    }
    if (active) {
        int lv = lane; asm volatile("" : "+v"(lv)); const int c = lv & 31, hh = lv >> 5;
#pragma unroll
        for (int d = 0; d < 4; ++d) { const float g0 = F.in[I_SUBN][32 * d + c], g1 = F.in[I_SUBN][128 + 32 * d + c];
#pragma unroll
            for (int i = 0; i < 16; ++i) { const int r = 32 * w + crow(i, hh);
                if (r < U.nq) { bf16* op = ATT + (U.mq0 + r) * DM + U.h * 256 + 32 * d + c;
                    const float o0 = bf2f(op[0]);
                    op[0] = (bf16)(pk2(o0 * sc[i] * g0, 0.f) & 0xffffu);
                    op[128] = (bf16)(pk2(O[d][i] * sc[i] * g1, 0.f) & 0xffffu); } } }
    }
}
DI void p_attn(Frame& F) {
    float d1 = 0.f, d2 = 0.f;
    for (int i = 0; i < 128; ++i) { d1 += F.in[I_LQ1][i] * F.in[I_LK1][i]; d2 += F.in[I_LQ2][i] * F.in[I_LK2][i]; }
    const float lam = __expf(d1) - __expf(d2) + LAM_INIT;
    const int nW = F.G, bx = blockIdx.x;
    for (int p = bx; p < 256 + DECB * 8; p += nW) {
        if (p < 256) { const int b = p >> 7, h = (p >> 4) & 7, j = p & 15;
#pragma unroll 1
            for (int k2 = 0; k2 < 2; ++k2) { const int qb = k2 ? 31 - j : j;
                AttnUnit U; U.samp = 0; U.b = b; U.h = h; U.nq = 256; U.qpos0 = qb * 256; U.nkeys = (qb + 1) * 256; U.mq0 = (size_t)b * SEQ + (size_t)qb * 256;
                attn_unit(F, U, lam); }
        } else { const int r = p - 256; AttnUnit U; U.samp = 1; U.b = r >> 3; U.h = r & 7; U.nq = DECS; U.qpos0 = PAST; U.nkeys = PAST + DECS; U.mq0 = (size_t)MP + (size_t)(r >> 3) * 16;
            attn_unit(F, U, lam); }
    }
}
#ifndef N_LAUNCH_MODE
#define N_LAUNCH_MODE 1
#endif
constexpr int N_PHASES = 16;
struct Args { const float* in[N_IN]; float* out; unsigned char* ws; int ph_lo, ph_hi; };
static_assert(sizeof(Args) == (N_IN + 2) * 8 + 8, "Args has no padding");
__global__ void __launch_bounds__(NWAVES * 64, 2) fwd(Args args) {
    extern __shared__ __attribute__((aligned(16))) unsigned char lds_raw[];
    Frame F;
    F.lds = (LAS unsigned char*)lds_raw;
    F.MISC = (volatile LAS unsigned*)(F.lds + LDSCTL_OFF);
    F.tid = threadIdx.x; F.lane = F.tid & 63; F.wave = __builtin_amdgcn_readfirstlane(F.tid >> 6);
    F.G = gridDim.x; { const int bx = blockIdx.x; F.vcu = (F.G % 8 == 0) ? (bx % 8) * (F.G / 8) + bx / 8 : bx; }
    F.in = args.in; F.out = args.out; F.ws = args.ws; F.ctl = (unsigned*)(args.ws + WS_CTL);
    for (int u = F.tid; u < (LDS_BYTES - LDSCTL_OFF) / 4; u += NWAVES * 64) ((LAS unsigned*)(F.lds + LDSCTL_OFF))[u] = 0u;
    __syncthreads();
    XcdBarrier bar; bar.bar = F.ctl + CW_BAR; bar.x = 0; bar.st = nullptr;
    if (N_LAUNCH_MODE == 1) bar = xcd_barrier_post(F.ctl + CW_BAR, F.MISC + 8);
    const int lo = args.ph_lo, hi = args.ph_hi;
#ifndef PHASE_MASK
#define PHASE_MASK 0xffff
#endif
#define IN(k) (((PHASE_MASK >> (k)) & 1) && lo <= (k) && (k) < hi)
#define SEAM(k) do { if (IN(k) && IN((k) + 1)) xcd_barrier(bar); } while (0)
    unsigned char* ws = args.ws;
    PG8_LAS unsigned char* ring = (PG8_LAS unsigned char*)F.lds;
    bf16* HB = (bf16*)(ws + WS_HB);
    float* H = args.out;
#define SSQP(i) ((float*)(ws + WS_SSQ + (size_t)(i) * SSQ_STRIDE))

    if (IN(0)) { p0_prologue(F); } SEAM(0);
    if (IN(1)) {
        pg8::Gemm g{HB, (const bf16*)(ws + WS_WIN), M, INWP, DM}; pg8::StaticOrder S; S.init(M, INWP, F.G, (int)blockIdx.x);
        pg8::EpiBf E{SSQP(0), (bf16*)(ws + WS_QKV), QKVW, QKVW, (bf16*)(ws + WS_Z), VW, VW, (float*)(ws + WS_BA), 64, 64};
        pg8::gemm_phase<pg8::EpiBf, pg8::StaticOrder, PG8_ALIGN, PG8_SP2>(ring, g, S, E);
    } SEAM(1);
    if (IN(2)) { p_gdnconv(F); } SEAM(2);
    if (IN(3)) { p_prep(F); } SEAM(3);
    if (IN(4)) { p_scan(F); } SEAM(4);
    if (IN(5)) {
        pg8::Gemm g{(const bf16*)(args.out + O_PK), (const bf16*)(ws + WS_WOUT), M, DM, VW}; pg8::StaticOrder S; S.init(M, DM, F.G, (int)blockIdx.x);
        pg8::EpiRes E{args.in[I_XP], args.in[I_XS] - (size_t)MP * DM, H, HB, SSQP(1)};
        pg8::gemm_phase<pg8::EpiRes, pg8::StaticOrder, PG8_ALIGN, PG8_SP2>(ring, g, S, E);
    } SEAM(5);
    if (IN(6)) {
        pg8::Gemm g{HB, (const bf16*)(ws + WS_WUP0), M, UPW, DM}; pg8::StaticOrder S; S.init(M, UPW, F.G, (int)blockIdx.x);
        pg8::EpiBf E{SSQP(1), (bf16*)(ws + WS_UP), UPW, UPW, nullptr, 0, 0, nullptr, 0, 0};
        pg8::gemm_phase<pg8::EpiBf, pg8::StaticOrder, PG8_ALIGN, PG8_SP2>(ring, g, S, E);
    } SEAM(6);
    if (IN(7)) { p_ffnconv(F, 0); } SEAM(7);
    if (IN(8)) {
        pg8::Gemm g{(const bf16*)(ws + WS_ACT), (const bf16*)(ws + WS_WDN0), M, DM, DFF}; pg8::StaticOrder S; S.init(M, DM, F.G, (int)blockIdx.x);
        pg8::EpiRes E{H, H, H, HB, SSQP(2)};
        pg8::gemm_phase<pg8::EpiRes, pg8::StaticOrder, PG8_ALIGN, PG8_SP2>(ring, g, S, E);
    } SEAM(8);
    if (IN(9)) {
        pg8::Gemm g{HB, (const bf16*)(ws + WS_WKVQ), M, 6144, DM}; pg8::StaticOrder S; S.init(M, 6144, F.G, (int)blockIdx.x);
        pg8::EpiKVQ E{SSQP(2), args.out, (bf16*)(ws + WS_KB), (WS_VB - WS_KB) / 2};
        static_assert(WS_QB - WS_VB == WS_VB - WS_KB, "K, V, Q bf16 buffers equally spaced");
        pg8::gemm_phase<pg8::EpiKVQ, pg8::StaticOrder, PG8_ALIGN, PG8_SP2>(ring, g, S, E);
    } SEAM(9);
    if (IN(10)) { p_attn(F); } SEAM(10);
    if (IN(11)) {
        pg8::Gemm g{(const bf16*)(ws + WS_ATT), (const bf16*)(ws + WS_WO), M, DM, DM}; pg8::StaticOrder S; S.init(M, DM, F.G, (int)blockIdx.x);
        pg8::EpiRes E{H, H, H, HB, SSQP(3)};
        pg8::gemm_phase<pg8::EpiRes, pg8::StaticOrder, PG8_ALIGN, PG8_SP2>(ring, g, S, E);
    } SEAM(11);
    if (IN(12)) {
        pg8::Gemm g{HB, (const bf16*)(ws + WS_WUP1), M, UPW, DM}; pg8::StaticOrder S; S.init(M, UPW, F.G, (int)blockIdx.x);
        pg8::EpiBf E{SSQP(3), (bf16*)(ws + WS_UP), UPW, UPW, nullptr, 0, 0, nullptr, 0, 0};
        pg8::gemm_phase<pg8::EpiBf, pg8::StaticOrder, PG8_ALIGN, PG8_SP2>(ring, g, S, E);
    } SEAM(12);
    if (IN(13)) { p_ffnconv(F, 1); } SEAM(13);
    if (IN(14)) {
        pg8::Gemm g{(const bf16*)(ws + WS_ACT), (const bf16*)(ws + WS_WDN1), M, DM, DFF}; pg8::StaticOrder S; S.init(M, DM, F.G, (int)blockIdx.x);
        pg8::EpiRes E{H, H, H, nullptr, SSQP(4)};
        pg8::gemm_phase<pg8::EpiRes, pg8::StaticOrder, PG8_ALIGN, PG8_SP2>(ring, g, S, E);
    } SEAM(14);
    if (IN(15)) { p_final(F); }
#undef IN
#undef SEAM
}

extern "C" void kernel_launch(void* const* d_in, const int* in_sizes, int n_in, void* d_out, int out_size, void* d_ws, size_t ws_size, hipStream_t stream) {
    static int grid = 0;
    if (grid == 0) {
        if (n_in != N_IN || (size_t)out_size != O_END || ws_size < WS_END) { fprintf(stderr, "kernel_launch: shape mismatch: n_in %d out %d ws %zu (need %zu)\n", n_in, out_size, ws_size, (size_t)WS_END); grid = -1; return; }
        int dev = 0, cus = 0;
        if (hipGetDevice(&dev) != hipSuccess || hipDeviceGetAttribute(&cus, hipDeviceAttributeMultiprocessorCount, dev) != hipSuccess) { grid = -1; return; }
        if (hipFuncSetAttribute((const void*)fwd, hipFuncAttributeMaxDynamicSharedMemorySize, LDS_BYTES) != hipSuccess) { fprintf(stderr, "kernel_launch: hipFuncSetAttribute failed\n"); grid = -1; return; }
        int per_cu = 0;
        if (hipOccupancyMaxActiveBlocksPerMultiprocessor(&per_cu, (const void*)fwd, NWAVES * 64, LDS_BYTES) != hipSuccess || per_cu < 1) fprintf(stderr, "kernel_launch: occupancy query reports %d\n", per_cu);
        (void)hipGetLastError();
        grid = cus;
    }
    if (grid < 0) return;
    (void)hipMemsetAsync((char*)d_ws + WS_CTL, 0, CTL_ZERO_BYTES, stream);
    Args a{};
    for (int i = 0; i < N_IN; ++i) a.in[i] = (const float*)d_in[i];
    a.out = (float*)d_out; a.ws = (unsigned char*)d_ws;
    if (N_LAUNCH_MODE == 1) { a.ph_lo = 0; a.ph_hi = N_PHASES; hipLaunchKernelGGL(fwd, dim3(grid), dim3(NWAVES * 64), LDS_BYTES, stream, a); }
    else for (int p = 0; p < N_PHASES; ++p) { a.ph_lo = p; a.ph_hi = p + 1; hipLaunchKernelGGL(fwd, dim3(grid), dim3(NWAVES * 64), LDS_BYTES, stream, a); }
    const hipError_t le = hipPeekAtLastError();
    if (le != hipSuccess) fprintf(stderr, "kernel_launch: launch failed: %s\n", hipGetErrorName(le));
}
```

Measured before the change: 8.886 ms.

## Rewrite diff-attention with pipelined K/V staging, transpose reads, and bf16 cache copies

Rewrites the attention phase. It double-buffers K/V tiles in swizzled LDS with register prefetch, reads V through ds_read_b64_tr_b16 transposed loads, and computes both softmax maps in one pass. Each head is split across wave pairs that merge their max/sum statistics through LDS, and units are handed out from a dynamic atomic queue in 128-query chunks. The fp32 decode caches are converted to contiguous bf16 copies during the earlier GEMM phases, which removes per-tile conversion and branching inside attention at the cost of extra workspace traffic. A debug TWICE_MASK repeat macro is also added, off by default.

```diff
diff --git a/kernel.hip b/kernel.hip
--- a/kernel.hip
+++ b/kernel.hip
@@ -106,7 +106,7 @@
 };
 struct EpiKVQ {
     static constexpr bool PERM = false, AFTER_DRAIN = false;
-    const float* ssq; float* dout; bf16_t* KB; size_t kvq_stride;
+    const float* ssq; float* dout; bf16_t* KB; size_t kvq_stride; bf16_t* KC; size_t kc_stride;
     __device__ __forceinline__ void operator()(const f32x4 (&acc)[2][2][4][2], const Unit& u, int wr, int wc, int fr, int fq) const {
         const int row0 = u.pm * BM + wr * 64 + fr; const int colt = u.pn * BM, which = colt >> 11, cb = (colt & 2047) + wc * 32 + 4 * fq;
         float rs[2][4]; row_rstd(ssq, row0, fq, rs);
@@ -122,7 +122,9 @@
 #pragma unroll
                     for (int n = 0; n < 2; ++n) { const size_t o2 = off + bj * HALF + n * 16; const f32x4 o = acc[ai][bj][m][n] * r;
                         if (fo) *(f32x4*)(fo + o2) = o;
-                        u32x2 w; w.x = cvt_pk_bf16(o[0], o[1]); w.y = cvt_pk_bf16(o[2], o[3]); *(u32x2*)(bb + o2) = w; } }
+                        u32x2 w; w.x = cvt_pk_bf16(o[0], o[1]); w.y = cvt_pk_bf16(o[2], o[3]); *(u32x2*)(bb + o2) = w;
+                        if (which < 2 && u.pm * BM >= MP) { const int ms = row0 + ai * HALF + m * 16 - MP;
+                            *(u32x2*)(KC + (size_t)which * kc_stride + ((size_t)(ms >> 4) * (2048 + 16) + 2048 + (ms & 15)) * DM + cb + bj * HALF + n * 16) = w; } } }
     }
 };
 
@@ -261,6 +263,8 @@
 constexpr size_t WS_HB = 261 * MiB;
 constexpr size_t WS_RA = 326 * MiB;
 constexpr size_t WS_QKV = WS_RA, WS_Z = WS_RA + 260 * MiB, WS_UP = WS_RA;
+constexpr size_t WS_KC = WS_RA, WS_VC = WS_RA + 130 * MiB;
+static_assert(WS_KC + (size_t)DECB * (PAST + DECS) * DM * 2 <= WS_VC && WS_VC + (size_t)DECB * (PAST + DECS) * DM * 2 <= WS_RA + 390 * MiB, "cache copies");
 constexpr size_t WS_RB = 716 * MiB;
 constexpr size_t WS_QN = WS_RB, WS_KN = WS_RB + 65 * MiB, WS_VV = WS_RB + 130 * MiB, WS_TP = WS_RB + 260 * MiB, WS_PP = WS_RB + 328 * MiB;
 constexpr size_t WS_ACT = WS_RB;
@@ -715,187 +719,207 @@
         for (int j = 0; j < 8; ++j) { const f32x4 v = y4[64 * j]; y4[64 * j] = v * rstd * g4[64 * j]; }
     }
 }
-constexpr int AT_K0 = 0, AT_K1 = 17408, AT_VT = 34816, AT_BT = 71680;
+DI void p_cacheconv(Frame& F, const float* src, bf16* dst) {
+    const size_t nthr = (size_t)F.G * 512, t0 = (size_t)F.vcu * 512 + F.tid;
+    constexpr size_t NP = (size_t)DECB * PAST * DM / 8;
+    for (size_t p = t0; p < NP; p += nthr) {
+        const size_t row = p >> 8, c8 = p & 255, b = row >> 11, key = row & 2047;
+        const f32x4 a = *(const f32x4*)(src + p * 8), bq = *(const f32x4*)(src + p * 8 + 4);
+        v4u o; o.x = pk2(a[0], a[1]); o.y = pk2(a[2], a[3]); o.z = pk2(bq[0], bq[1]); o.w = pk2(bq[2], bq[3]);
+        *(v4u*)(dst + (b * (PAST + DECS) + key) * DM + c8 * 8) = o;
+    }
+}
+constexpr int AT_K = 0, AT_V = 65536, AT_W = 131072, AT_BT = 147456, AT_X = 149504;
 constexpr float ATT_C = 0.08838834764831845f * 1.4426950408889634f;
 constexpr float LAM_INIT = 0.35550906759718507f;
-struct AttnUnit { int samp, b, h, nq, qpos0, nkeys; size_t mq0; };
+constexpr int CW_ATTQ = 64;
+struct AttnUnit { const bf16* Kp; const bf16* Vp; int h, nq, qpos0, nkeys; size_t mq0; };
 DI int t5_bucket(int rel) { const int n = rel < 0 ? -rel : rel; int v; if (n < 8) v = n; else { v = 2 + (31 - __builtin_clz((unsigned)(n * n))); v = v > 15 ? 15 : v; } return (rel > 0 ? 16 : 0) + v; }
-DI void attn_stage(Frame& F, const AttnUnit& U, const int kt, const bool withV, const int dvh) {
-    int tid = F.tid; asm volatile("" : "+v"(tid));
-    LAS unsigned char* lds = F.lds;
-    const bf16* KB = (const bf16*)(F.ws + WS_KB); const bf16* VB = (const bf16*)(F.ws + WS_VB);
-#pragma unroll
-    for (int p4 = 0; p4 < 4; ++p4) {
-        const int p = tid + 512 * p4, mm = p >> 10, key = (p >> 4) & 63, cc = p & 15, kg = kt * 64 + key;
-        v4u kv = {0u, 0u, 0u, 0u};
-        if (kg < U.nkeys) {
-            if (!U.samp) kv = *(const v4u*)(KB + ((size_t)U.b * SEQ + kg) * DM + (2 * U.h + mm) * 128 + cc * 8);
-            else if (kg >= PAST) kv = *(const v4u*)(KB + ((size_t)MP + U.b * 16 + (kg - PAST)) * DM + (2 * U.h + mm) * 128 + cc * 8);
-            else { const float* sp = F.in[I_CK] + (((size_t)U.b * PAST + kg) * 16 + 2 * U.h + mm) * 128 + cc * 8; const f32x4 a = *(const f32x4*)sp, bq = *(const f32x4*)(sp + 4);
-                kv.x = pk2(a[0], a[1]); kv.y = pk2(a[2], a[3]); kv.z = pk2(bq[0], bq[1]); kv.w = pk2(bq[2], bq[3]); }
-        }
-        *(LAS v4u*)(lds + (mm ? AT_K1 : AT_K0) + key * LDK + cc * 16) = kv;
-    }
+#define KSWZ(row, colB) ((row) * 256 + ((colB) ^ (((row) & 7) << 4)))
+DI int v_st(int k, int c) { return ((k >> 3) * 8 + (c >> 5)) * 512 + ((k & 7) * 32 + (c & 31)) * 2; }
+DI int v_rd_base(int lane) { return ((lane & 3) << 3) | (((lane >> 2) & 3) << 6) | (((lane >> 4) & 1) << 5) | (((lane >> 5) & 1) << 8); }
+template <int OFF> DI bf16x4 tr_read(int vb) { bf16x4 r; asm volatile("ds_read_b64_tr_b16 %0, %1 offset:%2" : "=&v"(r) : "v"(vb), "i"(OFF) : "memory"); return r; }
+struct AtStage { v4u k[4]; v4u v[4]; };
+DI void at_load(AtStage& S, const AttnUnit& U, const int kt, const bool withV, int tid) {
+    asm volatile("" : "+v"(tid));
+#pragma unroll
+    for (int i = 0; i < 4; ++i) { const int key = 32 * (i & 1) + (tid >> 4); int kg = kt * 64 + key; kg = kg < U.nkeys ? kg : U.nkeys - 1;
+        S.k[i] = *(const v4u*)(U.Kp + (size_t)kg * DM + (2 * U.h + (i >> 1)) * 128 + (tid & 15) * 8); }
     if (withV) {
 #pragma unroll
-        for (int p4 = 0; p4 < 2; ++p4) {
-            const int p = tid + 512 * p4, key = p & 63, cc = p >> 6, kg = kt * 64 + key, dv0 = dvh * 128 + cc * 8;
-            float vf[8];
-#pragma unroll
-            for (int e = 0; e < 8; ++e) vf[e] = 0.f;
-            if (kg < U.nkeys) {
-                if (!U.samp) unpack8(*(const v4u*)(VB + ((size_t)U.b * SEQ + kg) * DM + U.h * 256 + dv0), vf);
-                else if (kg >= PAST) unpack8(*(const v4u*)(VB + ((size_t)MP + U.b * 16 + (kg - PAST)) * DM + U.h * 256 + dv0), vf);
-                else { const float* sp = F.in[I_CV] + (((size_t)U.b * PAST + kg) * 8 + U.h) * 256 + dv0; const f32x4 a = *(const f32x4*)sp, bq = *(const f32x4*)(sp + 4);
-                    vf[0] = a[0]; vf[1] = a[1]; vf[2] = a[2]; vf[3] = a[3]; vf[4] = bq[0]; vf[5] = bq[1]; vf[6] = bq[2]; vf[7] = bq[3]; }
-            }
-#pragma unroll
-            for (int e = 0; e < 8; ++e) *(LAS bf16*)(lds + AT_VT + (cc * 8 + e) * LDT + key * 2) = (bf16)(pk2(vf[e], 0.f) & 0xffffu);
-        }
-    }
-}
-DI void attn_scores1(Frame& F, const AttnUnit& U, const bf16x8 (&qfm)[8], const int koff, const int kt, const int half, const int qpos_lane, const bool far, f32x16& t1, const int c, const int hh) {
-    LAS unsigned char* lds = F.lds;
-    f32x16 a1 = {};
-#pragma unroll
-    for (int s = 0; s < 8; ++s) a1 = MFMA32(*(const LAS bf16x8*)(lds + koff + (32 * half + c) * LDK + 32 * s + 16 * hh), qfm[s], a1);
+        for (int i = 0; i < 4; ++i) { const int g = (tid >> 6) + 8 * i, key = (g >> 2) * 8 + (tid & 7), cc = (g & 3) * 8 + ((tid >> 3) & 7); int kg = kt * 64 + key; kg = kg < U.nkeys ? kg : U.nkeys - 1;
+            S.v[i] = *(const v4u*)(U.Vp + (size_t)kg * DM + U.h * 256 + cc * 8); }
+    }
+}
+DI void at_store(const AtStage& S, LAS unsigned char* lds, const int buf, const bool withV, int tid) {
+    asm volatile("" : "+v"(tid));
+#pragma unroll
+    for (int i = 0; i < 4; ++i) { const int key = 32 * (i & 1) + (tid >> 4);
+        *(LAS v4u*)(lds + AT_K + buf * 32768 + (i >> 1) * 16384 + KSWZ(key, (tid & 15) * 16)) = S.k[i]; }
+    if (withV) {
+#pragma unroll
+        for (int i = 0; i < 4; ++i) { const int g = (tid >> 6) + 8 * i, key = (g >> 2) * 8 + (tid & 7), cc = (g & 3) * 8 + ((tid >> 3) & 7);
+            *(LAS v4u*)(lds + AT_V + buf * 32768 + v_st(key, cc * 8)) = S.v[i]; }
+    }
+}
+template <int NBATCH> DI void at_scores2(LAS unsigned char* lds, const AttnUnit& U, const bf16x8 (&qf)[2][8], const int kbase, const int kt, const int pi, const int qpos_lane, const int mode, f32x16& t1, f32x16& t2, const int c, const int hh) {
+    f32x16 a1 = {}, a2 = {};
+#pragma unroll
+    for (int s0 = 0; s0 < 8; s0 += NBATCH) {
+        bf16x8 k0[NBATCH], k1[NBATCH];
+#pragma unroll
+        for (int s = 0; s < NBATCH; ++s) { k0[s] = *(const LAS bf16x8*)(lds + kbase + KSWZ(32 * pi + c, 32 * (s0 + s) + 16 * hh)); k1[s] = *(const LAS bf16x8*)(lds + kbase + 16384 + KSWZ(32 * pi + c, 32 * (s0 + s) + 16 * hh)); }
+        __builtin_amdgcn_sched_barrier(0);
+#pragma unroll
+        for (int s = 0; s < NBATCH; ++s) { a1 = MFMA32(k0[s], qf[0][s0 + s], a1); a2 = MFMA32(k1[s], qf[1][s0 + s], a2); }
+        __builtin_amdgcn_sched_barrier(0);
+    }
     const LAS float* bt = (const LAS float*)(lds + AT_BT);
-    if (far) { const float bc = bt[0];
-#pragma unroll
-        for (int i = 0; i < 16; ++i) t1[i] = a1[i] * ATT_C + bc;
+    if (mode == 0) { const float bc = bt[0];
+#pragma unroll
+        for (int i = 0; i < 16; ++i) { t1[i] = a1[i] * ATT_C + bc; t2[i] = a2[i] * ATT_C + bc; }
     } else {
-#pragma unroll
-        for (int i = 0; i < 16; ++i) { const int kg = kt * 64 + 32 * half + crow(i, hh); int rel = kg - qpos_lane; rel = rel < -256 ? -256 : rel; rel = rel > 255 ? 255 : rel;
-            const float bc = bt[rel + 256]; t1[i] = (kg < U.nkeys) ? a1[i] * ATT_C + bc : -1e30f; }
-    }
-}
+        float bc[16];
+#pragma unroll
+        for (int i = 0; i < 16; ++i) { int rel = kt * 64 + 32 * pi + crow(i, hh) - qpos_lane; rel = rel < -256 ? -256 : rel; rel = rel > 255 ? 255 : rel; bc[i] = bt[rel + 256]; }
+        if (mode == 2) {
+#pragma unroll
+            for (int i = 0; i < 16; ++i) bc[i] = (kt * 64 + 32 * pi + crow(i, hh) < U.nkeys) ? bc[i] : -1e30f;
+        }
+#pragma unroll
+        for (int i = 0; i < 16; ++i) { t1[i] = a1[i] * ATT_C + bc[i]; t2[i] = a2[i] * ATT_C + bc[i]; }
+    }
+}
+#define PK(L, H) (bf16x8){L[0], L[1], L[2], L[3], H[0], H[1], H[2], H[3]}
+template <int D0> DI void at_pv_two(f32x16& oa, f32x16& ob, const int vb, const bf16x8 (&wf)[4]) {
+    const bf16x4 l0 = tr_read<D0 * 512 + 0 * 8192>(vb), h0 = tr_read<D0 * 512 + 0 * 8192 + 4096>(vb), l1 = tr_read<D0 * 512 + 1 * 8192>(vb), h1 = tr_read<D0 * 512 + 1 * 8192 + 4096>(vb);
+    const bf16x4 l2 = tr_read<D0 * 512 + 2 * 8192>(vb), h2 = tr_read<D0 * 512 + 2 * 8192 + 4096>(vb), l3 = tr_read<D0 * 512 + 3 * 8192>(vb), h3 = tr_read<D0 * 512 + 3 * 8192 + 4096>(vb);
+    const bf16x4 m0 = tr_read<D0 * 512 + 512 + 0 * 8192>(vb), n0 = tr_read<D0 * 512 + 512 + 0 * 8192 + 4096>(vb), m1 = tr_read<D0 * 512 + 512 + 1 * 8192>(vb), n1 = tr_read<D0 * 512 + 512 + 1 * 8192 + 4096>(vb);
+    const bf16x4 m2 = tr_read<D0 * 512 + 512 + 2 * 8192>(vb), n2 = tr_read<D0 * 512 + 512 + 2 * 8192 + 4096>(vb), m3 = tr_read<D0 * 512 + 512 + 3 * 8192>(vb), n3 = tr_read<D0 * 512 + 512 + 3 * 8192 + 4096>(vb);
+    asm volatile("s_waitcnt lgkmcnt(0)" ::: "memory"); __builtin_amdgcn_sched_barrier(0);
+    oa = MFMA32(wf[0], PK(l0, h0), oa); ob = MFMA32(wf[0], PK(m0, n0), ob); oa = MFMA32(wf[1], PK(l1, h1), oa); ob = MFMA32(wf[1], PK(m1, n1), ob);
+    oa = MFMA32(wf[2], PK(l2, h2), oa); ob = MFMA32(wf[2], PK(m2, n2), ob); oa = MFMA32(wf[3], PK(l3, h3), oa); ob = MFMA32(wf[3], PK(m3, n3), ob);
+}
+#undef PK
 DI void attn_unit(Frame& F, const AttnUnit& U, const float lam) {
-    const int tid = F.tid, w = F.wave, lane = F.lane, c = lane & 31, hh = lane >> 5;
+    const int tid = F.tid, w = F.wave, lane = F.lane, rt = w >> 1, pi = w & 1;
     LAS unsigned char* lds = F.lds;
     const bf16* QB = (const bf16*)(F.ws + WS_QB); bf16* ATT = (bf16*)(F.ws + WS_ATT);
     __syncthreads();
     { const int rel = tid - 256; *(LAS float*)(lds + AT_BT + tid * 4) = F.in[I_RELB][t5_bucket(rel) * 8 + U.h] * 1.4426950408889634f; }
-    const bool active = 32 * w < U.nq;
-    const int qrow = 32 * w + c, qpos_lane = U.qpos0 + qrow, qchunk = (U.qpos0 + 32 * w) >> 6;
+    const bool active = 32 * rt < U.nq;
+    const int qchunk = (U.qpos0 + 32 * rt) >> 6;
     bf16x8 qf[2][8];
-#pragma unroll
-    for (int mm = 0; mm < 2; ++mm)
-#pragma unroll
-        for (int s = 0; s < 8; ++s) qf[mm][s] = (qrow < U.nq) ? *(const bf16x8*)(QB + (U.mq0 + qrow) * DM + (2 * U.h + mm) * 128 + 16 * s + 8 * hh) : (bf16x8){0, 0, 0, 0, 0, 0, 0, 0};
+    { const int c = lane & 31, hh = lane >> 5, qrow = 32 * rt + c;
+#pragma unroll
+      for (int mm = 0; mm < 2; ++mm)
+#pragma unroll
+        for (int s = 0; s < 8; ++s) qf[mm][s] = (qrow < U.nq) ? *(const bf16x8*)(QB + (U.mq0 + qrow) * DM + (2 * U.h + mm) * 128 + 16 * s + 8 * hh) : (bf16x8){0, 0, 0, 0, 0, 0, 0, 0}; }
     const int ntiles = (U.nkeys + 63) >> 6;
+    AtStage S;
     float m1 = -1e30f, m2 = -1e30f, l1 = 0.f, l2 = 0.f;
+    at_load(S, U, 0, false, tid); at_store(S, lds, 0, false, tid);
+    __syncthreads();
     for (int kt = 0; kt < ntiles; ++kt) {
+        if (kt + 1 < ntiles) at_load(S, U, kt + 1, false, tid);
+        if (active && kt <= qchunk) {
+            const int mode = (kt * 64 + 63 >= U.nkeys) ? 2 : ((kt * 64 + 32 * pi + 31 - (U.qpos0 + 32 * rt)) <= -91 ? 0 : 1);
+            int lv = lane; asm volatile("" : "+v"(lv)); const int c = lv & 31, hh = lv >> 5; const int qpos_lane = U.qpos0 + 32 * rt + c;
+            f32x16 t1, t2; at_scores2<8>(lds, U, qf, AT_K + (kt & 1) * 32768, kt, pi, qpos_lane, mode, t1, t2, c, hh);
+            float x1 = t1[0], x2 = t2[0];
+#pragma unroll
+            for (int i = 1; i < 16; ++i) { x1 = fmaxf(x1, t1[i]); x2 = fmaxf(x2, t2[i]); }
+            x1 = fmaxf(x1, __shfl_xor(x1, 32)); x2 = fmaxf(x2, __shfl_xor(x2, 32));
+            const float n1 = fmaxf(m1, x1), n2 = fmaxf(m2, x2); float s1 = 0.f, s2 = 0.f;
+#pragma unroll
+            for (int i = 0; i < 16; ++i) { s1 += __builtin_amdgcn_exp2f(t1[i] - n1); s2 += __builtin_amdgcn_exp2f(t2[i] - n2); }
+            l1 = l1 * __builtin_amdgcn_exp2f(m1 - n1) + s1; m1 = n1; l2 = l2 * __builtin_amdgcn_exp2f(m2 - n2) + s2; m2 = n2;
+        }
+        if (kt + 1 < ntiles) at_store(S, lds, (kt + 1) & 1, false, tid);
         __syncthreads();
-        attn_stage(F, U, kt, false, 0);
+    }
+    l1 += __shfl_xor(l1, 32); l2 += __shfl_xor(l2, 32);
+    { LAS float* xs = (LAS float*)(lds + AT_X) + w * 128;
+      if (lane < 32) { xs[lane] = m1; xs[32 + lane] = l1; xs[64 + lane] = m2; xs[96 + lane] = l2; }
+      __syncthreads();
+      const LAS float* xo = (const LAS float*)(lds + AT_X) + (w ^ 1) * 128; const int c = lane & 31;
+      const float pm1 = xo[c], pl1 = xo[32 + c], pm2 = xo[64 + c], pl2 = xo[96 + c];
+      const float M1 = fmaxf(m1, pm1), M2 = fmaxf(m2, pm2);
+      l1 = l1 * __builtin_amdgcn_exp2f(m1 - M1) + pl1 * __builtin_amdgcn_exp2f(pm1 - M1); m1 = M1;
+      l2 = l2 * __builtin_amdgcn_exp2f(m2 - M2) + pl2 * __builtin_amdgcn_exp2f(pm2 - M2); m2 = M2; }
+    const float il1 = 1.0f / l1, il2 = lam / l2;
+    f32x16 O[4];
+#pragma unroll
+    for (int d = 0; d < 4; ++d) O[d] = (f32x16){};
+    at_load(S, U, 0, true, tid);
+    __syncthreads();
+    at_store(S, lds, 0, true, tid);
+    __syncthreads();
+    for (int kt = 0; kt < ntiles; ++kt) {
+        if (kt + 1 < ntiles) at_load(S, U, kt + 1, true, tid);
+        const bool vis = active && kt <= qchunk;
+        if (vis) {
+            const int mode = (kt * 64 + 63 >= U.nkeys) ? 2 : ((kt * 64 + 32 * pi + 31 - (U.qpos0 + 32 * rt)) <= -91 ? 0 : 1);
+            int lv = lane; asm volatile("" : "+v"(lv)); const int c = lv & 31, hh = lv >> 5; const int qpos_lane = U.qpos0 + 32 * rt + c;
+            float wv[16];
+            { f32x16 t1, t2; at_scores2<4>(lds, U, qf, AT_K + (kt & 1) * 32768, kt, pi, qpos_lane, mode, t1, t2, c, hh);
+#pragma unroll
+              for (int i = 0; i < 16; ++i) wv[i] = __builtin_amdgcn_exp2f(t1[i] - m1) * il1 - __builtin_amdgcn_exp2f(t2[i] - m2) * il2; }
+#pragma unroll
+            for (int s2 = 0; s2 < 2; ++s2) { v4u pw; pw.x = pk2(wv[8 * s2], wv[8 * s2 + 1]); pw.y = pk2(wv[8 * s2 + 2], wv[8 * s2 + 3]); pw.z = pk2(wv[8 * s2 + 4], wv[8 * s2 + 5]); pw.w = pk2(wv[8 * s2 + 6], wv[8 * s2 + 7]);
+                *(LAS v4u*)(lds + AT_W + ((rt * 4 + 2 * pi + s2) * 64 + lv) * 16) = pw; }
+        }
         __syncthreads();
-        if (active && kt <= qchunk) {
-            const bool far = (kt * 64 + 63 - (U.qpos0 + 32 * w)) <= -91 && (kt * 64 + 63 < U.nkeys);
-            int lv = lane; asm volatile("" : "+v"(lv)); const int c = lv & 31, hh = lv >> 5; const int qpos_lane = U.qpos0 + 32 * w + c;
-#pragma unroll
-            for (int half = 0; half < 2; ++half) {
-                { f32x16 t1; attn_scores1(F, U, qf[0], AT_K0, kt, half, qpos_lane, far, t1, c, hh);
-                  float x1 = t1[0];
-#pragma unroll
-                  for (int i = 1; i < 16; ++i) x1 = fmaxf(x1, t1[i]);
-                  x1 = fmaxf(x1, __shfl_xor(x1, 32)); const float n1 = fmaxf(m1, x1); float s1 = 0.f;
-#pragma unroll
-                  for (int i = 0; i < 16; ++i) s1 += __builtin_amdgcn_exp2f(t1[i] - n1);
-                  l1 = l1 * __builtin_amdgcn_exp2f(m1 - n1) + s1; m1 = n1; }
-                { f32x16 t2; attn_scores1(F, U, qf[1], AT_K1, kt, half, qpos_lane, far, t2, c, hh);
-                  float x2 = t2[0];
-#pragma unroll
-                  for (int i = 1; i < 16; ++i) x2 = fmaxf(x2, t2[i]);
-                  x2 = fmaxf(x2, __shfl_xor(x2, 32)); const float n2 = fmaxf(m2, x2); float s2 = 0.f;
-#pragma unroll
-                  for (int i = 0; i < 16; ++i) s2 += __builtin_amdgcn_exp2f(t2[i] - n2);
-                  l2 = l2 * __builtin_amdgcn_exp2f(m2 - n2) + s2; m2 = n2; }
-            }
-        }
-    }
-    l1 += __shfl_xor(l1, 32); l2 += __shfl_xor(l2, 32);
-    const float il1 = 1.0f / l1, il2 = lam / l2;
-    f32x16 O[4]; float sc[16];
-    LAS float* ssl = (LAS float*)(lds + AT_BT + 2048) + w * 32;
-    bf16* scr = (bf16*)(F.ws + WS_ATT);
-#pragma unroll 1
-    for (int dvh = 0; dvh < 2; ++dvh) {
-#pragma unroll
-        for (int d = 0; d < 4; ++d) O[d] = (f32x16){};
-        for (int kt = 0; kt < ntiles; ++kt) {
-            __syncthreads();
-            attn_stage(F, U, kt, true, dvh);
-            __syncthreads();
-            if (active && kt <= qchunk) {
-                const bool far = (kt * 64 + 63 - (U.qpos0 + 32 * w)) <= -91 && (kt * 64 + 63 < U.nkeys);
-                int lv = lane; asm volatile("" : "+v"(lv)); const int c = lv & 31, hh = lv >> 5; const int qpos_lane = U.qpos0 + 32 * w + c;
-#pragma unroll
-                for (int half = 0; half < 2; ++half) {
-                    float wv[16];
-                    { f32x16 t1; attn_scores1(F, U, qf[0], AT_K0, kt, half, qpos_lane, far, t1, c, hh);
-#pragma unroll
-                      for (int i = 0; i < 16; ++i) wv[i] = __builtin_amdgcn_exp2f(t1[i] - m1) * il1; }
-                    { f32x16 t2; attn_scores1(F, U, qf[1], AT_K1, kt, half, qpos_lane, far, t2, c, hh);
-#pragma unroll
-                      for (int i = 0; i < 16; ++i) wv[i] -= __builtin_amdgcn_exp2f(t2[i] - m2) * il2; }
-#pragma unroll
-                    for (int s2 = 0; s2 < 2; ++s2) {
-                        v4u pw; pw.x = pk2(wv[8 * s2], wv[8 * s2 + 1]); pw.y = pk2(wv[8 * s2 + 2], wv[8 * s2 + 3]); pw.z = pk2(wv[8 * s2 + 4], wv[8 * s2 + 5]); pw.w = pk2(wv[8 * s2 + 6], wv[8 * s2 + 7]);
-                        const bf16x8 wfrag = __builtin_bit_cast(bf16x8, pw);
-                        const int key0 = 32 * half + 16 * s2 + 4 * hh;
-#pragma unroll
-                        for (int d = 0; d < 4; ++d) {
-                            const LAS unsigned char* vp = lds + AT_VT + (32 * d + c) * LDT + key0 * 2;
-                            const v2u lo = *(const LAS v2u*)vp, hi = *(const LAS v2u*)(vp + 16);
-                            v4u vv; vv.x = lo.x; vv.y = lo.y; vv.z = hi.x; vv.w = hi.y;
-                            O[d] = MFMA32(wfrag, __builtin_bit_cast(bf16x8, vv), O[d]);
-                        }
-                    }
-                }
-            }
-        }
+        if (vis) {
+            int lv = lane; asm volatile("" : "+v"(lv));
+            bf16x8 wf[4];
+#pragma unroll
+            for (int ks = 0; ks < 4; ++ks) wf[ks] = *(const LAS bf16x8*)(lds + AT_W + ((rt * 4 + ks) * 64 + lv) * 16);
+            const int vb = (int)(unsigned)(size_t)(lds + AT_V + (kt & 1) * 32768 + pi * 2048) + v_rd_base(lv);
+            at_pv_two<0>(O[0], O[1], vb, wf); at_pv_two<2>(O[2], O[3], vb, wf);
+        }
+        if (kt + 1 < ntiles) at_store(S, lds, (kt + 1) & 1, true, tid);
+        __syncthreads();
+    }
+    {
+        int lv = lane; asm volatile("" : "+v"(lv)); const int c = lv & 31, hh = lv >> 5;
+        LAS float* xs = (LAS float*)(lds + AT_X) + w * 128;
+        float ssa[16];
+#pragma unroll
+        for (int i = 0; i < 16; ++i) { float a = 0.f;
+#pragma unroll
+            for (int d = 0; d < 4; ++d) a += O[d][i] * O[d][i];
+            a += __shfl_xor(a, 1); a += __shfl_xor(a, 2); a += __shfl_xor(a, 4); a += __shfl_xor(a, 8); a += __shfl_xor(a, 16);
+            ssa[i] = a; if (c == 0) xs[crow(i, hh)] = a; }
+        __syncthreads();
+        const LAS float* xo = (const LAS float*)(lds + AT_X) + (w ^ 1) * 128;
         if (active) {
 #pragma unroll
-            for (int i = 0; i < 16; ++i) { float a = 0.f;
-#pragma unroll
-                for (int d = 0; d < 4; ++d) a += O[d][i] * O[d][i];
-                a += __shfl_xor(a, 1); a += __shfl_xor(a, 2); a += __shfl_xor(a, 4); a += __shfl_xor(a, 8); a += __shfl_xor(a, 16);
-                if (dvh == 0) { if (c == 0) ssl[crow(i, hh)] = a; }
-                else { LDS_WAIT(); sc[i] = rsqrtf((a + ssl[crow(i, hh)]) * (1.0f / 256.0f) + 1e-5f) * (1.0f - LAM_INIT); } }
-            if (dvh == 0) {
-                int lv = lane; asm volatile("" : "+v"(lv)); const int c = lv & 31, hh = lv >> 5;
-#pragma unroll
-                for (int d = 0; d < 4; ++d)
-#pragma unroll
-                    for (int i = 0; i < 16; ++i) { const int r = 32 * w + crow(i, hh);
-                        if (r < U.nq) scr[(U.mq0 + r) * DM + U.h * 256 + 32 * d + c] = (bf16)(pk2(O[d][i], 0.f) & 0xffffu); }
-            }
-        }
-    }
-    if (active) {
-        int lv = lane; asm volatile("" : "+v"(lv)); const int c = lv & 31, hh = lv >> 5;
-#pragma unroll
-        for (int d = 0; d < 4; ++d) { const float g0 = F.in[I_SUBN][32 * d + c], g1 = F.in[I_SUBN][128 + 32 * d + c];
-#pragma unroll
-            for (int i = 0; i < 16; ++i) { const int r = 32 * w + crow(i, hh);
-                if (r < U.nq) { bf16* op = ATT + (U.mq0 + r) * DM + U.h * 256 + 32 * d + c;
-                    const float o0 = bf2f(op[0]);
-                    op[0] = (bf16)(pk2(o0 * sc[i] * g0, 0.f) & 0xffffu);
-                    op[128] = (bf16)(pk2(O[d][i] * sc[i] * g1, 0.f) & 0xffffu); } } }
+            for (int i = 0; i < 16; ++i) { const int r = 32 * rt + crow(i, hh);
+                const float sc = rsqrtf((ssa[i] + xo[crow(i, hh)]) * (1.0f / 256.0f) + 1e-5f) * (1.0f - LAM_INIT);
+                if (r < U.nq) { bf16* op = ATT + (U.mq0 + r) * DM + U.h * 256 + 128 * pi + c;
+#pragma unroll
+                    for (int d = 0; d < 4; ++d) op[32 * d] = (bf16)(pk2(O[d][i] * sc * F.in[I_SUBN][128 * pi + 32 * d + c], 0.f) & 0xffffu); } }
+        }
     }
 }
 DI void p_attn(Frame& F) {
     float d1 = 0.f, d2 = 0.f;
     for (int i = 0; i < 128; ++i) { d1 += F.in[I_LQ1][i] * F.in[I_LK1][i]; d2 += F.in[I_LQ2][i] * F.in[I_LK2][i]; }
     const float lam = __expf(d1) - __expf(d2) + LAM_INIT;
-    const int nW = F.G, bx = blockIdx.x;
-    for (int p = bx; p < 256 + DECB * 8; p += nW) {
-        if (p < 256) { const int b = p >> 7, h = (p >> 4) & 7, j = p & 15;
-#pragma unroll 1
-            for (int k2 = 0; k2 < 2; ++k2) { const int qb = k2 ? 31 - j : j;
-                AttnUnit U; U.samp = 0; U.b = b; U.h = h; U.nq = 256; U.qpos0 = qb * 256; U.nkeys = (qb + 1) * 256; U.mq0 = (size_t)b * SEQ + (size_t)qb * 256;
-                attn_unit(F, U, lam); }
-        } else { const int r = p - 256; AttnUnit U; U.samp = 1; U.b = r >> 3; U.h = r & 7; U.nq = DECS; U.qpos0 = PAST; U.nkeys = PAST + DECS; U.mq0 = (size_t)MP + (size_t)(r >> 3) * 16;
-            attn_unit(F, U, lam); }
+    const bf16* KB = (const bf16*)(F.ws + WS_KB); const bf16* VB = (const bf16*)(F.ws + WS_VB);
+    const bf16* KC = (const bf16*)(F.ws + WS_KC); const bf16* VC = (const bf16*)(F.ws + WS_VC);
+    constexpr int NSU = DECB * 8, NPU = NB * 8 * 64;
+    for (;;) {
+        __syncthreads();
+        if (F.tid == 0) F.MISC[16] = atomicAdd(F.ctl + CW_ATTQ, 1u);
+        __syncthreads();
+        const int p = (int)F.MISC[16];
+        if (p >= NSU + NPU) break;
+        AttnUnit U;
+        if (p < NSU) { const int b = p >> 3; U.h = p & 7; U.Kp = KC + (size_t)b * (PAST + DECS) * DM; U.Vp = VC + (size_t)b * (PAST + DECS) * DM; U.nq = DECS; U.qpos0 = PAST; U.nkeys = PAST + DECS; U.mq0 = (size_t)MP + (size_t)b * DECS; }
+        else { const int r = p - NSU, bh = r >> 6, u = 63 - (r & 63), b = bh >> 3; U.h = bh & 7; U.Kp = KB + (size_t)b * SEQ * DM; U.Vp = VB + (size_t)b * SEQ * DM; U.nq = 128; U.qpos0 = u * 128; U.nkeys = (u + 1) * 128; U.mq0 = (size_t)b * SEQ + (size_t)u * 128; }
+        attn_unit(F, U, lam);
     }
 }
 #ifndef N_LAUNCH_MODE
@@ -921,22 +945,26 @@
 #define PHASE_MASK 0xffff
 #endif
 #define IN(k) (((PHASE_MASK >> (k)) & 1) && lo <= (k) && (k) < hi)
+#ifndef TWICE_MASK
+#define TWICE_MASK 0
+#endif
 #define SEAM(k) do { if (IN(k) && IN((k) + 1)) xcd_barrier(bar); } while (0)
+#define REP(k) for (int rep_ = 0; rep_ < (((TWICE_MASK >> (k)) & 1) ? 2 : 1); ++rep_, (((TWICE_MASK >> (k)) & 1) && rep_ == 1 ? xcd_barrier(bar) : (void)0))
     unsigned char* ws = args.ws;
     PG8_LAS unsigned char* ring = (PG8_LAS unsigned char*)F.lds;
     bf16* HB = (bf16*)(ws + WS_HB);
     float* H = args.out;
 #define SSQP(i) ((float*)(ws + WS_SSQ + (size_t)(i) * SSQ_STRIDE))
 
-    if (IN(0)) { p0_prologue(F); } SEAM(0);
+    if (IN(0)) { REP(0) p0_prologue(F); } SEAM(0);
     if (IN(1)) {
         pg8::Gemm g{HB, (const bf16*)(ws + WS_WIN), M, INWP, DM}; pg8::StaticOrder S; S.init(M, INWP, F.G, (int)blockIdx.x);
         pg8::EpiBf E{SSQP(0), (bf16*)(ws + WS_QKV), QKVW, QKVW, (bf16*)(ws + WS_Z), VW, VW, (float*)(ws + WS_BA), 64, 64};
         pg8::gemm_phase<pg8::EpiBf, pg8::StaticOrder, PG8_ALIGN, PG8_SP2>(ring, g, S, E);
     } SEAM(1);
-    if (IN(2)) { p_gdnconv(F); } SEAM(2);
-    if (IN(3)) { p_prep(F); } SEAM(3);
-    if (IN(4)) { p_scan(F); } SEAM(4);
+    if (IN(2)) { REP(2) p_gdnconv(F); } SEAM(2);
+    if (IN(3)) { REP(3) p_prep(F); } SEAM(3);
+    if (IN(4)) { REP(4) p_scan(F); } SEAM(4);
     if (IN(5)) {
         pg8::Gemm g{(const bf16*)(args.out + O_PK), (const bf16*)(ws + WS_WOUT), M, DM, VW}; pg8::StaticOrder S; S.init(M, DM, F.G, (int)blockIdx.x);
         pg8::EpiRes E{args.in[I_XP], args.in[I_XS] - (size_t)MP * DM, H, HB, SSQP(1)};
@@ -947,19 +975,21 @@
         pg8::EpiBf E{SSQP(1), (bf16*)(ws + WS_UP), UPW, UPW, nullptr, 0, 0, nullptr, 0, 0};
         pg8::gemm_phase<pg8::EpiBf, pg8::StaticOrder, PG8_ALIGN, PG8_SP2>(ring, g, S, E);
     } SEAM(6);
-    if (IN(7)) { p_ffnconv(F, 0); } SEAM(7);
+    if (IN(7)) { REP(7) p_ffnconv(F, 0); } SEAM(7);
     if (IN(8)) {
         pg8::Gemm g{(const bf16*)(ws + WS_ACT), (const bf16*)(ws + WS_WDN0), M, DM, DFF}; pg8::StaticOrder S; S.init(M, DM, F.G, (int)blockIdx.x);
         pg8::EpiRes E{H, H, H, HB, SSQP(2)};
         pg8::gemm_phase<pg8::EpiRes, pg8::StaticOrder, PG8_ALIGN, PG8_SP2>(ring, g, S, E);
+        p_cacheconv(F, args.in[I_CK], (bf16*)(ws + WS_KC));
     } SEAM(8);
     if (IN(9)) {
         pg8::Gemm g{HB, (const bf16*)(ws + WS_WKVQ), M, 6144, DM}; pg8::StaticOrder S; S.init(M, 6144, F.G, (int)blockIdx.x);
-        pg8::EpiKVQ E{SSQP(2), args.out, (bf16*)(ws + WS_KB), (WS_VB - WS_KB) / 2};
+        pg8::EpiKVQ E{SSQP(2), args.out, (bf16*)(ws + WS_KB), (WS_VB - WS_KB) / 2, (bf16*)(ws + WS_KC), (WS_VC - WS_KC) / 2};
         static_assert(WS_QB - WS_VB == WS_VB - WS_KB, "K, V, Q bf16 buffers equally spaced");
         pg8::gemm_phase<pg8::EpiKVQ, pg8::StaticOrder, PG8_ALIGN, PG8_SP2>(ring, g, S, E);
+        p_cacheconv(F, args.in[I_CV], (bf16*)(ws + WS_VC));
     } SEAM(9);
-    if (IN(10)) { p_attn(F); } SEAM(10);
+    if (IN(10)) { REP(10) p_attn(F); } SEAM(10);
     if (IN(11)) {
         pg8::Gemm g{(const bf16*)(ws + WS_ATT), (const bf16*)(ws + WS_WO), M, DM, DM}; pg8::StaticOrder S; S.init(M, DM, F.G, (int)blockIdx.x);
         pg8::EpiRes E{H, H, H, HB, SSQP(3)};
```

Result: faster. 8.101 ms (-8.8%).
